# Kernel tuning notes

Measured on AMD Instinct MI355X. Metric: run time of the kernel, lower is better.

Reference implementation:

```python
"""Hybrid diffusion / flow-matching backbone: DEPTH layers of parallel head-group token mixing plus a gated ConvFFN, over latent tokens with an un-noised context prefix sharing the same weights.

Inputs: x (BATCH, SEQ, D_MODEL) latent tokens on a flattened grid (row = t // GRID_W, col = t % GRID_W);
c (BATCH, D_MODEL) per-sample conditioning; ctx (BATCH, CTX_LEN, D_MODEL) context tokens;
c_ctx (D_MODEL,) learned conditioning vector for context tokens; per-layer weights stacked on a leading DEPTH axis.
Output: (BATCH, SEQ, D_MODEL) latent stream after the final RMSNorm.
"""
import math
import jax, jax.numpy as jnp
from jax import lax

D_MODEL = 1024
BATCH = 4
SEQ = 8192
DEPTH = 4

GRID_W = 64
CTX_LEN = 256
HEAD_DIM = 64
MIX_WIDTH = D_MODEL
N_GROUPS = 4
GROUP_WIDTH = MIX_WIDTH // N_GROUPS
DIFF_HEADS = GROUP_WIDTH // HEAD_DIM
DIFF_QK_DIM = HEAD_DIM // 2
SWA_HEADS = GROUP_WIDTH // HEAD_DIM
SWA_KV_HEADS = 2
SWA_GROUP = SWA_HEADS // SWA_KV_HEADS
SWA_WINDOW = 128
SWA_BLOCK = 128
NA_HEADS = GROUP_WIDTH // HEAD_DIM
NA_ROWS_MAX = 8
NA_COLS = 16
SCONV_CH = GROUP_WIDTH
SCONV_WIDTH = 3
D_FF = 2816
FFN_CONV_WIDTH = 3
Q_BLOCK = 128
ROPE_THETA = 10000.0
EPS = 1e-6
NEG_INF = -1e30

A_Q = DIFF_HEADS * 2 * DIFF_QK_DIM
A_K = A_Q
A_V = DIFF_HEADS * HEAD_DIM
A_COLS = A_Q + A_K + A_V
B_Q = SWA_HEADS * HEAD_DIM
B_KV = SWA_KV_HEADS * HEAD_DIM
B_COLS = B_Q + 2 * B_KV
C_W = NA_HEADS * HEAD_DIM
C_COLS = 3 * C_W
D_COLS = 3 * SCONV_CH
IN_COLS = A_COLS + B_COLS + C_COLS + D_COLS


def rmsnorm(x, w):
    xf = x.astype(jnp.float32)
    y = xf * lax.rsqrt(jnp.mean(xf * xf, axis=-1, keepdims=True) + EPS)
    return (y * w.astype(jnp.float32)).astype(x.dtype)


def modulate(x, shift, scale):
    return x * (1.0 + scale) + shift


def dwconv3(x, w):
    xp = jnp.pad(x, ((0, 0), (1, 1), (0, 0)))
    return xp[:, :-2] * w[0] + xp[:, 1:-1] * w[1] + xp[:, 2:] * w[2]


def axial_rope_angles(n_tokens, dim):
    t = jnp.arange(n_tokens)
    rows = (t // GRID_W).astype(jnp.float32)
    cols = (t % GRID_W).astype(jnp.float32)
    quarter = dim // 4
    freqs = ROPE_THETA ** (-(jnp.arange(quarter, dtype=jnp.float32) / quarter))
    return rows[:, None] * freqs[None], cols[:, None] * freqs[None]


def _rot_half(x, ang):
    cos = jnp.cos(ang).astype(x.dtype)
    sin = jnp.sin(ang).astype(x.dtype)
    x1, x2 = jnp.split(x, 2, axis=-1)
    return jnp.concatenate([x1 * cos - x2 * sin, x2 * cos + x1 * sin], axis=-1)


def apply_axial_rope(x, ang_row, ang_col):
    half = x.shape[-1] // 2
    return jnp.concatenate([_rot_half(x[..., :half], ang_row), _rot_half(x[..., half:], ang_col)], axis=-1)


def merge_heads(o):
    b, h, s, d = o.shape
    return o.transpose(0, 2, 1, 3).reshape(b, s, h * d)


def diff_attention(h_l, h_c, lam_q1, lam_k1, lam_q2, lam_k2, subln_w, layer_idx, ang_row, ang_col, need_ctx):
    f32 = jnp.float32
    lambda_init = 0.8 - 0.6 * math.exp(-0.3 * layer_idx)
    lam = (jnp.exp(jnp.sum(lam_q1.astype(f32) * lam_k1.astype(f32)))
           - jnp.exp(jnp.sum(lam_q2.astype(f32) * lam_k2.astype(f32))) + lambda_init)
    scale = DIFF_QK_DIM ** -0.5

    def qkv(h):
        b, s, _ = h.shape
        q = h[..., :A_Q].reshape(b, s, DIFF_HEADS, 2, DIFF_QK_DIM).transpose(0, 2, 3, 1, 4)
        k = h[..., A_Q:A_Q + A_K].reshape(b, s, DIFF_HEADS, 2, DIFF_QK_DIM).transpose(0, 2, 3, 1, 4)
        v = h[..., A_Q + A_K:].reshape(b, s, DIFF_HEADS, HEAD_DIM).transpose(0, 2, 1, 3)
        return q, k, v

    def attend(q, k, v):
        s = jnp.einsum('bhiqd,bhikd->bhiqk', q, k).astype(f32) * scale
        p = jax.nn.softmax(s, axis=-1)
        w = (p[:, :, 0] - lam * p[:, :, 1]).astype(v.dtype)
        o = jnp.einsum('bhqk,bhkd->bhqd', w, v)
        return rmsnorm(o, subln_w) * (1.0 - lambda_init)

    ql, kl, vl = qkv(h_l)
    qc, kc, vc = qkv(h_c)
    ql = apply_axial_rope(ql, ang_row, ang_col)
    kl = apply_axial_rope(kl, ang_row, ang_col)
    k_all = jnp.concatenate([kl, kc], axis=3)
    v_all = jnp.concatenate([vl, vc], axis=2)
    b, h, _, s, d = ql.shape
    nb = s // Q_BLOCK
    qb = ql.reshape(b, h, 2, nb, Q_BLOCK, d).transpose(3, 0, 1, 2, 4, 5)
    ob = lax.map(lambda q: attend(q, k_all, v_all), qb)
    o_l = merge_heads(ob.transpose(1, 2, 0, 3, 4).reshape(b, h, s, HEAD_DIM))
    o_c = merge_heads(attend(qc, kc, vc)) if need_ctx else None
    return o_l, o_c


def window_gqa(h_l, h_c, sink, ang_row, ang_col, need_ctx):
    f32 = jnp.float32
    scale = HEAD_DIM ** -0.5
    sink_f = sink.astype(f32).reshape(SWA_KV_HEADS, SWA_GROUP)

    def qkv(h):
        b, s, _ = h.shape
        q = h[..., :B_Q].reshape(b, s, SWA_KV_HEADS, SWA_GROUP, HEAD_DIM).transpose(0, 2, 3, 1, 4)
        k = h[..., B_Q:B_Q + B_KV].reshape(b, s, SWA_KV_HEADS, HEAD_DIM).transpose(0, 2, 1, 3)
        v = h[..., B_Q + B_KV:].reshape(b, s, SWA_KV_HEADS, HEAD_DIM).transpose(0, 2, 1, 3)
        return q, k, v

    ql, kl, vl = qkv(h_l)
    qc, kc, vc = qkv(h_c)
    ql = apply_axial_rope(ql, ang_row, ang_col)
    kl = apply_axial_rope(kl, ang_row, ang_col)
    b, _, _, s, d = ql.shape
    n_ctx = kc.shape[2]
    nb = s // SWA_BLOCK
    pad = ((0, 0), (0, 0), (SWA_BLOCK, SWA_BLOCK), (0, 0))
    kp = jnp.pad(kl, pad).reshape(b, SWA_KV_HEADS, nb + 2, SWA_BLOCK, d)
    vp = jnp.pad(vl, pad).reshape(b, SWA_KV_HEADS, nb + 2, SWA_BLOCK, d)
    kband = jnp.concatenate([kp[:, :, 0:nb], kp[:, :, 1:nb + 1], kp[:, :, 2:nb + 2]], axis=3)
    vband = jnp.concatenate([vp[:, :, 0:nb], vp[:, :, 1:nb + 1], vp[:, :, 2:nb + 2]], axis=3)
    qb = ql.reshape(b, SWA_KV_HEADS, SWA_GROUP, nb, SWA_BLOCK, d)
    s_loc = jnp.einsum('bkgnqd,bknjd->bkgnqj', qb, kband).astype(f32) * scale
    blk = jnp.arange(nb)[:, None, None]
    qpos = blk * SWA_BLOCK + jnp.arange(SWA_BLOCK)[None, :, None]
    kpos = blk * SWA_BLOCK - SWA_BLOCK + jnp.arange(3 * SWA_BLOCK)[None, None, :]
    band = (jnp.abs(kpos - qpos) <= SWA_WINDOW) & (kpos >= 0) & (kpos < s)
    s_loc = jnp.where(band, s_loc, NEG_INF)
    s_ctx = jnp.einsum('bkgnqd,bkld->bkgnql', qb, kc).astype(f32) * scale
    s_snk = jnp.broadcast_to(sink_f[None, :, :, None, None, None], s_loc.shape[:-1] + (1,))
    p = jax.nn.softmax(jnp.concatenate([s_loc, s_ctx, s_snk], axis=-1), axis=-1)
    nk = 3 * SWA_BLOCK
    o = (jnp.einsum('bkgnqj,bknjd->bkgnqd', p[..., :nk].astype(vl.dtype), vband)
         + jnp.einsum('bkgnql,bkld->bkgnqd', p[..., nk:nk + n_ctx].astype(vl.dtype), vc))
    o_l = merge_heads(o.reshape(b, SWA_HEADS, s, d))
    o_c = None
    if need_ctx:
        sc = jnp.einsum('bkgqd,bkld->bkgql', qc, kc).astype(f32) * scale
        sc_snk = jnp.broadcast_to(sink_f[None, :, :, None, None], sc.shape[:-1] + (1,))
        pc = jax.nn.softmax(jnp.concatenate([sc, sc_snk], axis=-1), axis=-1)
        oc = jnp.einsum('bkgql,bkld->bkgqd', pc[..., :n_ctx].astype(vc.dtype), vc)
        o_c = merge_heads(oc.reshape(b, SWA_HEADS, n_ctx, d))
    return o_l, o_c


def neighborhood_attention(h_l, h_c, rpb, need_ctx):
    f32 = jnp.float32
    scale = HEAD_DIM ** -0.5

    def qkv(h):
        b, s, _ = h.shape
        q = h[..., :C_W].reshape(b, s, NA_HEADS, HEAD_DIM).transpose(0, 2, 1, 3)
        k = h[..., C_W:2 * C_W].reshape(b, s, NA_HEADS, HEAD_DIM).transpose(0, 2, 1, 3)
        v = h[..., 2 * C_W:].reshape(b, s, NA_HEADS, HEAD_DIM).transpose(0, 2, 1, 3)
        return q, k, v

    ql, kl, vl = qkv(h_l)
    qc, kc, vc = qkv(h_c)
    b, h, s, d = ql.shape
    n_ctx = kc.shape[2]
    rows = s // GRID_W
    kr = min(NA_ROWS_MAX, rows)
    qg = ql.reshape(b, h, rows, GRID_W, d)
    kg = kl.reshape(b, h, rows, GRID_W, d)
    vg = vl.reshape(b, h, rows, GRID_W, d)
    r = jnp.arange(rows)
    row_start = jnp.clip(r - kr // 2, 0, rows - kr)
    key_rows = row_start[:, None] + jnp.arange(kr)[None, :]
    krows = jnp.take(kg, key_rows, axis=2)
    vrows = jnp.take(vg, key_rows, axis=2)
    s_loc = jnp.einsum('bhrqd,bhrjcd->bhrqjc', qg, krows).astype(f32) * scale
    cq = jnp.arange(GRID_W)
    col_start = jnp.clip(cq - NA_COLS // 2, 0, GRID_W - NA_COLS)
    ck = jnp.arange(GRID_W)
    col_mask = (ck[None, :] >= col_start[:, None]) & (ck[None, :] < col_start[:, None] + NA_COLS)
    dr = key_rows - r[:, None]
    dc = jnp.clip(ck[None, :] - cq[:, None], -(NA_COLS - 1), NA_COLS - 1)
    bias = rpb[:, (dr + NA_ROWS_MAX - 1)[:, None, :, None], (dc + NA_COLS - 1)[None, :, None, :]]
    s_loc = jnp.where(col_mask[None, None, None, :, None, :], s_loc + bias[None].astype(f32), NEG_INF)
    s_loc = s_loc.reshape(b, h, rows, GRID_W, kr * GRID_W)
    s_ctx = jnp.einsum('bhrqd,bhld->bhrql', qg, kc).astype(f32) * scale
    p = jax.nn.softmax(jnp.concatenate([s_loc, s_ctx], axis=-1), axis=-1)
    nk = kr * GRID_W
    p_loc = p[..., :nk].reshape(b, h, rows, GRID_W, kr, GRID_W).astype(vl.dtype)
    o = (jnp.einsum('bhrqjc,bhrjcd->bhrqd', p_loc, vrows)
         + jnp.einsum('bhrql,bhld->bhrqd', p[..., nk:].astype(vl.dtype), vc))
    o_l = merge_heads(o.reshape(b, h, s, d))
    o_c = None
    if need_ctx:
        sc = jnp.einsum('bhqd,bhkd->bhqk', qc, kc).astype(f32) * scale
        pc = jax.nn.softmax(sc, axis=-1).astype(vc.dtype)
        o_c = merge_heads(jnp.einsum('bhqk,bhkd->bhqd', pc, vc))
    return o_l, o_c


def short_conv_mixer(h_l, h_c, conv_w, need_ctx):
    def run(h):
        bg = h[..., :SCONV_CH]
        cg = h[..., SCONV_CH:2 * SCONV_CH]
        xi = h[..., 2 * SCONV_CH:]
        return bg * dwconv3(cg * xi, conv_w)
    o_l = run(h_l)
    o_c = run(h_c) if need_ctx else None
    return o_l, o_c


def conv_ffn(h, w_up, conv_w, conv_b, w_down):
    u = dwconv3(h @ w_up, conv_w) + conv_b
    g, v = jnp.split(u, 2, axis=-1)
    return (jax.nn.silu(g) * v) @ w_down


def setup_inputs(seed: int = 0) -> dict:
    key = jax.random.key(seed)
    ks = jax.random.split(key, 24)
    f32 = jnp.float32
    nrm = lambda k, shape, s: jax.random.normal(k, shape, f32) * s
    return {
        "x": nrm(ks[0], (BATCH, SEQ, D_MODEL), 1.0),
        "c": nrm(ks[1], (BATCH, D_MODEL), 1.0),
        "ctx": nrm(ks[2], (BATCH, CTX_LEN, D_MODEL), 1.0),
        "c_ctx": nrm(ks[3], (D_MODEL,), 1.0),
        "norm_mix_w": 1.0 + nrm(ks[4], (DEPTH, D_MODEL), 0.01),
        "norm_ffn_w": 1.0 + nrm(ks[5], (DEPTH, D_MODEL), 0.01),
        "w_mod": nrm(ks[6], (DEPTH, D_MODEL, 6 * D_MODEL), 0.5 * D_MODEL ** -0.5),
        "b_mod": nrm(ks[7], (DEPTH, 6 * D_MODEL), 0.02),
        "w_in": nrm(ks[8], (DEPTH, D_MODEL, IN_COLS), D_MODEL ** -0.5),
        "w_out": nrm(ks[9], (DEPTH, MIX_WIDTH, D_MODEL), MIX_WIDTH ** -0.5),
        "diff_lambda_q1": nrm(ks[10], (DEPTH, DIFF_QK_DIM), 0.1),
        "diff_lambda_k1": nrm(ks[11], (DEPTH, DIFF_QK_DIM), 0.1),
        "diff_lambda_q2": nrm(ks[12], (DEPTH, DIFF_QK_DIM), 0.1),
        "diff_lambda_k2": nrm(ks[13], (DEPTH, DIFF_QK_DIM), 0.1),
        "diff_subln_w": 1.0 + nrm(ks[14], (DEPTH, HEAD_DIM), 0.01),
        "swa_sink": nrm(ks[15], (DEPTH, SWA_HEADS), 0.5),
        "na_rpb": nrm(ks[16], (DEPTH, NA_HEADS, 2 * NA_ROWS_MAX - 1, 2 * NA_COLS - 1), 0.02),
        "sconv_w": nrm(ks[17], (DEPTH, SCONV_WIDTH, SCONV_CH), SCONV_WIDTH ** -0.5),
        "ffn_w_up": nrm(ks[18], (DEPTH, D_MODEL, 2 * D_FF), D_MODEL ** -0.5),
        "ffn_conv_w": nrm(ks[19], (DEPTH, FFN_CONV_WIDTH, 2 * D_FF), FFN_CONV_WIDTH ** -0.5),
        "ffn_conv_b": nrm(ks[20], (DEPTH, 2 * D_FF), 0.02),
        "ffn_w_down": nrm(ks[21], (DEPTH, D_FF, D_MODEL), D_FF ** -0.5),
        "final_norm_w": 1.0 + nrm(ks[22], (D_MODEL,), 0.01),
    }


def reference(x, c, ctx, c_ctx, norm_mix_w, norm_ffn_w, w_mod, b_mod, w_in, w_out,
              diff_lambda_q1, diff_lambda_k1, diff_lambda_q2, diff_lambda_k2, diff_subln_w,
              swa_sink, na_rpb, sconv_w, ffn_w_up, ffn_conv_w, ffn_conv_b, ffn_w_down, final_norm_w):
    s = x.shape[1]
    ang_a_row, ang_a_col = axial_rope_angles(s, DIFF_QK_DIM)
    ang_b_row, ang_b_col = axial_rope_angles(s, HEAD_DIM)
    c_act = jax.nn.silu(c)
    cc_act = jax.nn.silu(c_ctx)
    o1 = A_COLS
    o2 = o1 + B_COLS
    o3 = o2 + C_COLS
    xl, xc = x, ctx
    for l in range(DEPTH):
        need_ctx = l < DEPTH - 1
        mod_l = (c_act @ w_mod[l] + b_mod[l])[:, None, :]
        mod_c = (cc_act @ w_mod[l] + b_mod[l])[None, None, :]
        sh1, sc1, g1, sh2, sc2, g2 = jnp.split(mod_l, 6, axis=-1)
        csh1, csc1, cg1, csh2, csc2, cg2 = jnp.split(mod_c, 6, axis=-1)
        hl = modulate(rmsnorm(xl, norm_mix_w[l]), sh1, sc1) @ w_in[l]
        hc = modulate(rmsnorm(xc, norm_mix_w[l]), csh1, csc1) @ w_in[l]
        oa_l, oa_c = diff_attention(hl[..., :o1], hc[..., :o1], diff_lambda_q1[l], diff_lambda_k1[l],
                                    diff_lambda_q2[l], diff_lambda_k2[l], diff_subln_w[l], l,
                                    ang_a_row, ang_a_col, need_ctx)
        ob_l, ob_c = window_gqa(hl[..., o1:o2], hc[..., o1:o2], swa_sink[l], ang_b_row, ang_b_col, need_ctx)
        oc_l, oc_c = neighborhood_attention(hl[..., o2:o3], hc[..., o2:o3], na_rpb[l], need_ctx)
        od_l, od_c = short_conv_mixer(hl[..., o3:], hc[..., o3:], sconv_w[l], need_ctx)
        yl = jnp.concatenate([oa_l, ob_l, oc_l, od_l], axis=-1) @ w_out[l]
        xl = xl + g1 * yl
        fl = modulate(rmsnorm(xl, norm_ffn_w[l]), sh2, sc2)
        xl = xl + g2 * conv_ffn(fl, ffn_w_up[l], ffn_conv_w[l], ffn_conv_b[l], ffn_w_down[l])
        if need_ctx:
            yc = jnp.concatenate([oa_c, ob_c, oc_c, od_c], axis=-1) @ w_out[l]
            xc = xc + cg1 * yc
            fc = modulate(rmsnorm(xc, norm_ffn_w[l]), csh2, csc2)
            xc = xc + cg2 * conv_ffn(fc, ffn_w_up[l], ffn_conv_w[l], ffn_conv_b[l], ffn_w_down[l])
    return rmsnorm(xl, final_norm_w)
```

## Files before the change

kernel.hip:

```cpp
#include <hip/hip_runtime.h>
#include <hip/hip_cooperative_groups.h>
#include <cstdio>
#include <cstdint>
namespace cg = cooperative_groups;

#ifndef MK_MULTI
#define MK_MULTI 0
#endif

#ifndef REP_IN
#define REP_IN 1
#endif
#ifndef REP_UP
#define REP_UP 1
#endif
#ifndef REP_A
#define REP_A 1
#endif
#ifndef REP_OD
#define REP_OD 1
#endif
#ifndef REP_P
#define REP_P 1
#endif
#ifndef REP_M
#define REP_M 1
#endif

__device__ __forceinline__ int pg8_ltid() { int t = threadIdx.x; asm volatile("" : "+v"(t)); return t; }
namespace pg8 {
#define PG8_LAS __attribute__((address_space(3)))
typedef unsigned short bf16_t;
typedef short bf16x8 __attribute__((ext_vector_type(8)));
typedef float f32x4 __attribute__((ext_vector_type(4)));
typedef unsigned u32x4 __attribute__((ext_vector_type(4)));
constexpr int BM = 256, BK = 64, HALF = 128, HTB = HALF * BK * 2  , STAGE_BYTES = 8 * HTB, NXCD = 8, WGM = 8;

__host__ __device__ __forceinline__ int lds_byte(int r, int c) { const int st = (r >> 4) * 2 + (c >> 5), rr = r & 15, cc = c & 31, ob = rr * 64 + cc * 2; return st * 1024 + (ob ^ (((ob >> 9) & 1) << 5)); }
__host__ __device__ __forceinline__ void stage_rc(int b, int& R, int& C) { const int st = b / 1024, sb = b % 1024, swz = sb ^ (((sb >> 9) & 1) << 5); R = (st >> 1) * 16 + swz / 64; C = (st & 1) * 32 + (swz % 64) / 2; }
__host__ __device__ __forceinline__ int perm32(int rho) { const int n = rho >> 4, i = rho & 15; return 8 * (i >> 2) + 4 * n + (i & 3); }

struct Unit { int pm, pn; };
struct Gemm { const bf16_t* A; const bf16_t* Bt; int M, N, K, ldk; };

struct StaticOrder {
    int nM, nN, nwg, G, c;
    __host__ __device__ void init(int M, int N, int G_, int c_) { nM = M / BM; nN = N / BM; nwg = nM * nN; G = G_; c = c_; }
    __host__ __device__ bool next(int i, Unit& u) const {
        const long L = (long)i * G + c; if (L >= nwg) return false;
        int wgid = (int)L; { const int q = nwg / NXCD, r = nwg % NXCD, xcd = wgid % NXCD, off = wgid / NXCD; wgid = (xcd < r ? xcd * (q + 1) : r * (q + 1) + (xcd - r) * q) + off; }
        const int nig = WGM * nN, gid = wgid / nig, fm = gid * WGM, gsz = (nM - fm) < WGM ? (nM - fm) : WGM;
        u.pm = fm + ((wgid % nig) % gsz); u.pn = (wgid % nig) / gsz; return true;
    }
    __device__ __forceinline__ void a_ready(const Unit&) const {}
    __device__ __forceinline__ void done(const Unit&) const {}
};

__device__ __forceinline__ unsigned cvt_pk_bf16(float lo, float hi) { unsigned r; asm volatile("v_cvt_pk_bf16_f32 %0, %1, %2" : "=v"(r) : "v"(lo), "v"(hi)); return r; }
typedef unsigned u32x2 __attribute__((ext_vector_type(2)));

struct OneUnit {
    Unit u;
    __device__ __forceinline__ bool next(int i, Unit& o) const { if (i != 0) return false; o = u; return true; }
    __device__ __forceinline__ void a_ready(const Unit&) const {}
    __device__ __forceinline__ void done(const Unit&) const {}
};

struct EpiInProj {
    static constexpr bool PERM = false, AFTER_DRAIN = false;
    bf16_t* H; const float* tabA; const float* tabB;
    __device__ __forceinline__ void operator()(const f32x4 (&acc)[2][2][4][2], const Unit& u, int wr, int wc, int fr, int fq) const {
        const int pn = u.pn; const bool latent = u.pm < 128;
        const float scale = (pn == 0) ? 0.17677669529663687f * 1.4426950408889634f : ((pn == 3 || pn == 5) ? 0.125f * 1.4426950408889634f : 1.0f);
#pragma unroll
        for (int bj = 0; bj < 2; ++bj) {
            int mode = (pn == 0 || pn == 1) ? 1 : ((pn == 3 || (pn == 4 && bj == 0)) ? 2 : 0);
            if (!latent) mode = 0;
#ifdef TEST_NOROPE
            mode = 0;
#endif
#pragma unroll
            for (int ai = 0; ai < 2; ++ai)
#pragma unroll
                for (int m = 0; m < 4; ++m) {
                    const int r = u.pm * BM + ai * HALF + wr * 64 + m * 16 + fr;
                    f32x4 v0 = acc[ai][bj][m][0], v1 = acc[ai][bj][m][1];
                    if (mode != 0) {
                        const int t = r & 8191, trow = t >> 6, tcol = t & 63;
                        const float* tp;
                        if (mode == 1) { const int pos = (fq < 2) ? trow : tcol; tp = tabA + (pos * 8 + 4 * (fq & 1)) * 2; }
                        else { const int pos = (wc & 1) ? tcol : trow; tp = tabB + (pos * 16 + 4 * fq) * 2; }
                        const f32x4 cs0 = *(const f32x4*)tp, cs1 = *(const f32x4*)(tp + 4);
                        const float c0 = cs0[0], s0 = cs0[1], c1 = cs0[2], s1 = cs0[3], c2 = cs1[0], s2 = cs1[1], c3 = cs1[2], s3 = cs1[3];
                        f32x4 a = v0, b = v1;
                        v0[0] = a[0] * c0 - b[0] * s0; v1[0] = b[0] * c0 + a[0] * s0;
                        v0[1] = a[1] * c1 - b[1] * s1; v1[1] = b[1] * c1 + a[1] * s1;
                        v0[2] = a[2] * c2 - b[2] * s2; v1[2] = b[2] * c2 + a[2] * s2;
                        v0[3] = a[3] * c3 - b[3] * s3; v1[3] = b[3] * c3 + a[3] * s3;
                    }
                    v0 = v0 * scale; v1 = v1 * scale;
                    bf16_t* rowp = H + (size_t)r * 2816 + pn * BM + bj * HALF + wc * 32 + 4 * fq;
                    u32x2 w0, w1; w0.x = cvt_pk_bf16(v0[0], v0[1]); w0.y = cvt_pk_bf16(v0[2], v0[3]); w1.x = cvt_pk_bf16(v1[0], v1[1]); w1.y = cvt_pk_bf16(v1[2], v1[3]);
                    *(u32x2*)rowp = w0; *(u32x2*)(rowp + 16) = w1;
                }
        }
    }
};

struct EpiRes {
    static constexpr bool PERM = false, AFTER_DRAIN = false;
    const float* baseL; const float* baseC; float* outL; float* outC; const float* modl; int goff;
    __device__ __forceinline__ void operator()(const f32x4 (&acc)[2][2][4][2], const Unit& u, int wr, int wc, int fr, int fq) const {
        const bool ctx = u.pm >= 128; const int slot = ctx ? 4 : (u.pm >> 5);
        const int row0 = (ctx ? (u.pm - 128) : u.pm) * BM + wr * 64 + fr;
        const float* bp = ctx ? baseC : baseL; float* op = ctx ? outC : outL;
        const int col0 = u.pn * BM + wc * 32 + 4 * fq;
        f32x4 gv[2][2];
#pragma unroll
        for (int bj = 0; bj < 2; ++bj)
#pragma unroll
            for (int n = 0; n < 2; ++n) gv[bj][n] = *(const f32x4*)(modl + slot * 6144 + goff + col0 + bj * HALF + n * 16);
#pragma unroll
        for (int ai = 0; ai < 2; ++ai)
#pragma unroll
            for (int m = 0; m < 4; ++m) {
                const size_t off = (size_t)(row0 + ai * HALF + m * 16) * 1024 + col0;
#pragma unroll
                for (int bj = 0; bj < 2; ++bj)
#pragma unroll
                    for (int n = 0; n < 2; ++n) {
                        const f32x4 bs = *(const f32x4*)(bp + off + bj * HALF + n * 16);
                        *(f32x4*)(op + off + bj * HALF + n * 16) = bs + gv[bj][n] * acc[ai][bj][m][n];
                    }
                asm volatile("" ::: "memory");
            }
    }
};

struct EpiSlab {
    static constexpr bool PERM = false, AFTER_DRAIN = false;
    float* slab; const float* gate;
    __device__ __forceinline__ void operator()(const f32x4 (&acc)[2][2][4][2], const Unit& u, int wr, int wc, int fr, int fq) const {
        const int row0 = u.pm * BM + wr * 64 + fr, col0 = u.pn * BM + wc * 32 + 4 * fq;
#pragma unroll
        for (int bj = 0; bj < 2; ++bj)
#pragma unroll
            for (int n = 0; n < 2; ++n) {
                const f32x4 gv = *(const f32x4*)(gate + col0 + bj * HALF + n * 16);
#pragma unroll
                for (int ai = 0; ai < 2; ++ai)
#pragma unroll
                    for (int m = 0; m < 4; ++m)
                        *(f32x4*)(slab + (size_t)(row0 + ai * HALF + m * 16) * 1024 + col0 + bj * HALF + n * 16) = gv * acc[ai][bj][m][n];
            }
    }
};

struct EpiUpConv {
    static constexpr bool PERM = false, AFTER_DRAIN = true;
    bf16_t* ACT; const float* cw; const float* cb;
    static constexpr int TP = 520;
    __device__ __forceinline__ void fused(f32x4 (&acc)[2][2][4][2], const Unit& u, int wr, int wc, int fr, int fq, PG8_LAS unsigned char* lds, int wid, int lane) const {
#pragma unroll
        for (int ai = 0; ai < 2; ++ai)
#pragma unroll
            for (int m = 0; m < 4; ++m) {
                const int row = ai * HALF + wr * 64 + m * 16 + fr;
#pragma unroll
                for (int bj = 0; bj < 2; ++bj)
#pragma unroll
                    for (int n = 0; n < 2; ++n) {
                        const f32x4 v = acc[ai][bj][m][n]; u32x2 w; w.x = cvt_pk_bf16(v[0], v[1]); w.y = cvt_pk_bf16(v[2], v[3]);
                        *(PG8_LAS u32x2*)(lds + row * TP + (bj * HALF + wc * 32 + n * 16 + 4 * fq) * 2) = w;
                    }
            }
        const int tid = wid * 64 + lane, ch = tid & 15;
        const int gcol = u.pn * 128 + ch * 8;
        float wg[3][8], wv[3][8], bg[8], bv[8];
#pragma unroll
        for (int k = 0; k < 3; ++k) {
            const f32x4 a0 = *(const f32x4*)(cw + k * 5632 + gcol), a1 = *(const f32x4*)(cw + k * 5632 + gcol + 4);
            const f32x4 b0 = *(const f32x4*)(cw + k * 5632 + 2816 + gcol), b1 = *(const f32x4*)(cw + k * 5632 + 2816 + gcol + 4);
#pragma unroll
            for (int e = 0; e < 4; ++e) { wg[k][e] = a0[e]; wg[k][4 + e] = a1[e]; wv[k][e] = b0[e]; wv[k][4 + e] = b1[e]; }
        }
        {
            const f32x4 a0 = *(const f32x4*)(cb + gcol), a1 = *(const f32x4*)(cb + gcol + 4), b0 = *(const f32x4*)(cb + 2816 + gcol), b1 = *(const f32x4*)(cb + 2816 + gcol + 4);
#pragma unroll
            for (int e = 0; e < 4; ++e) { bg[e] = a0[e]; bg[4 + e] = a1[e]; bv[e] = b0[e]; bv[4 + e] = b1[e]; }
        }
        int seqlen, rowbase, ti;
        if (u.pm < 132) { const int s = u.pm / 33; ti = u.pm - s * 33; seqlen = 8192; rowbase = s * 8192; }
        else { const int q = u.pm - 132; const int s = q >> 1; ti = q & 1; seqlen = 256; rowbase = 32768 + s * 256; }
        asm volatile("s_waitcnt lgkmcnt(0)" ::: "memory"); __builtin_amdgcn_s_barrier(); asm volatile("" ::: "memory");
        for (int it = tid; it < 254 * 16; it += 512) {
            const int j = 1 + (it >> 4); const int t = 254 * ti - 1 + j;
            if (t < seqlen) {
                float g[8], v[8];
#pragma unroll
                for (int e = 0; e < 8; ++e) { g[e] = bg[e]; v[e] = bv[e]; }
#pragma unroll
                for (int k = 0; k < 3; ++k) {
                    const PG8_LAS unsigned char* rp = lds + (j - 1 + k) * TP + ch * 16;
                    const u32x2 g0 = *(const PG8_LAS u32x2*)rp, g1 = *(const PG8_LAS u32x2*)(rp + 8);
                    const u32x2 v0 = *(const PG8_LAS u32x2*)(rp + 256), v1 = *(const PG8_LAS u32x2*)(rp + 264);
                    const unsigned gw[4] = {g0.x, g0.y, g1.x, g1.y}, vw[4] = {v0.x, v0.y, v1.x, v1.y};
#pragma unroll
                    for (int e = 0; e < 4; ++e) {
                        g[2 * e] += wg[k][2 * e] * __uint_as_float(gw[e] << 16); g[2 * e + 1] += wg[k][2 * e + 1] * __uint_as_float(gw[e] & 0xffff0000u);
                        v[2 * e] += wv[k][2 * e] * __uint_as_float(vw[e] << 16); v[2 * e + 1] += wv[k][2 * e + 1] * __uint_as_float(vw[e] & 0xffff0000u);
                    }
                }
                float o[8];
#pragma unroll
                for (int e = 0; e < 8; ++e) o[e] = g[e] / (1.f + __expf(-g[e])) * v[e];
                u32x4 w; w.x = cvt_pk_bf16(o[0], o[1]); w.y = cvt_pk_bf16(o[2], o[3]); w.z = cvt_pk_bf16(o[4], o[5]); w.w = cvt_pk_bf16(o[6], o[7]);
                *(u32x4*)(ACT + (size_t)(rowbase + t) * 2816 + gcol) = w;
            }
        }
        asm volatile("s_waitcnt lgkmcnt(0)" ::: "memory"); __builtin_amdgcn_s_barrier(); asm volatile("" ::: "memory");
    }
};
template <class Epi, class Sched, bool ALIGN_EPI = false, bool SP2 = false>
__device__ __forceinline__ void gemm_phase(PG8_LAS unsigned char* lds, const Gemm g, const Sched& S, const Epi& E) {
    const int tid = pg8_ltid(), wid = __builtin_amdgcn_readfirstlane(tid >> 6), lane = tid & 63, wr = wid >> 2, wc = wid & 3, fr = lane & 15, fq = lane >> 4;
    const int K = g.ldk, nt = g.K / BK;
    unsigned voffA[2], voffB[2];
#pragma unroll
    for (int i = 0; i < 2; ++i) { int R, C; stage_rc(tid * 16 + i * 8192, R, C); const int Rb = Epi::PERM ? ((R & ~31) + perm32(R & 31)) : R;
        voffA[i] = (unsigned)(R * K + C) * 2u; voffB[i] = (unsigned)(Rb * K + C) * 2u; }
    const size_t kstep = (size_t)(BK * 2);
    const size_t hstep = (size_t)HALF * K * 2;
    const size_t tstep = 2 * hstep;
    const unsigned ldsw = (unsigned)wid * 1024u;
    const int aoff = lds_byte(wr * 64 + fr, fq * 8), boff = lds_byte(wc * 32 + fr, fq * 8);
#define PG8_SA(b, h) (((b) * 2 + (h)) * HTB)
#define PG8_SB(b, h) ((4 + (b) * 2 + (h)) * HTB)
#define PG8_STAGE(bufoff, gbase, voff) do { _Pragma("unroll") for (int _i = 0; _i < 2; ++_i) \
        __builtin_amdgcn_global_load_lds((const unsigned*)((const char*)(gbase) + (voff)[_i]), (PG8_LAS unsigned*)(lds + (bufoff) + ldsw + _i * 8192), 16, 0, 0); } while (0)
#define PG8_LDA(dst, b, h) do { _Pragma("unroll") for (int m = 0; m < 4; ++m) _Pragma("unroll") for (int k = 0; k < 2; ++k) dst[m][k] = *(const PG8_LAS bf16x8*)(lds + PG8_SA(b, h) + aoff + m * 2048 + k * 1024); } while (0)
#define PG8_LDB(dst, b, h) do { _Pragma("unroll") for (int n = 0; n < 2; ++n) _Pragma("unroll") for (int k = 0; k < 2; ++k) dst[n][k] = *(const PG8_LAS bf16x8*)(lds + PG8_SB(b, h) + boff + n * 2048 + k * 1024); } while (0)
#define PG8_MMA(ai, bj, At, Bt) do { __builtin_amdgcn_s_setprio(1); _Pragma("unroll") for (int m = 0; m < 4; ++m) _Pragma("unroll") for (int n = 0; n < 2; ++n) _Pragma("unroll") for (int k = 0; k < 2; ++k) \
        acc[ai][bj][m][n] = __builtin_amdgcn_mfma_f32_16x16x32_bf16(Bt[n][k], At[m][k], acc[ai][bj][m][n], 0, 0, 0); __builtin_amdgcn_s_setprio(0); } while (0)
#define PG8_WAIT_V(n) asm volatile("s_waitcnt vmcnt(" #n ")" ::: "memory")
#define PG8_WAIT_L(n) asm volatile("s_waitcnt lgkmcnt(" #n ")" ::: "memory")
#define PG8_BAR __builtin_amdgcn_s_barrier()
#define PG8_SCHED __builtin_amdgcn_sched_barrier(0)
    Unit cur, nxt; int ui = 0;
    if (!S.next(0, cur)) return;
    f32x4 acc[2][2][4][2];
#pragma unroll
    for (int a = 0; a < 2; ++a)
#pragma unroll
        for (int b = 0; b < 2; ++b)
#pragma unroll
            for (int m = 0; m < 4; ++m)
#pragma unroll
                for (int n = 0; n < 2; ++n) acc[a][b][m][n] = (f32x4){0.f, 0.f, 0.f, 0.f};
    bf16x8 At[4][2], B0[2][2], B1[2][2];
    const char* cA = (const char*)g.A + (size_t)cur.pm * tstep; const char* cB = (const char*)g.Bt + (size_t)cur.pn * tstep;
    S.a_ready(cur);
    if constexpr (SP2) {
        PG8_STAGE(PG8_SB(0, 0), cB, voffB); PG8_STAGE(PG8_SB(0, 1), cB + hstep, voffB); PG8_STAGE(PG8_SA(0, 0), cA, voffA); PG8_STAGE(PG8_SA(0, 1), cA + hstep, voffA);
        if (wr == 1) PG8_BAR;
        PG8_WAIT_V(2); PG8_BAR;
        PG8_STAGE(PG8_SB(1, 0), cB + kstep, voffB); PG8_STAGE(PG8_SA(1, 0), cA + kstep, voffA); PG8_STAGE(PG8_SB(1, 1), cB + hstep + kstep, voffB);
        PG8_WAIT_V(6); PG8_BAR;
    } else {
        PG8_STAGE(PG8_SB(0, 0), cB, voffB); PG8_STAGE(PG8_SA(0, 0), cA, voffA); PG8_STAGE(PG8_SB(0, 1), cB + hstep, voffB); PG8_STAGE(PG8_SA(0, 1), cA + hstep, voffA);
        if (wr == 1) PG8_BAR;
        PG8_WAIT_V(4); PG8_BAR;
        PG8_STAGE(PG8_SB(1, 0), cB + kstep, voffB); PG8_STAGE(PG8_SA(1, 0), cA + kstep, voffA); PG8_STAGE(PG8_SB(1, 1), cB + hstep + kstep, voffB);
        PG8_WAIT_V(6); PG8_BAR;
    }
    for (;;) {
        const bool has_next = S.next(ui + 1, nxt);
        const char* nA = has_next ? (const char*)g.A + (size_t)nxt.pm * tstep : cA; const char* nB = has_next ? (const char*)g.Bt + (size_t)nxt.pn * tstep : cB;
        for (int t = 0; t < nt; t += 2) {
            const bool last = (t == nt - 2);
            const char* a1 = cA + (size_t)(t + 1) * kstep;
            const char* a2 = last ? nA : cA + (size_t)(t + 2) * kstep; const char* b2 = last ? nB : cB + (size_t)(t + 2) * kstep;
            const char* a3 = a2 + kstep; const char* b3 = b2 + kstep;
            if (last && has_next) S.a_ready(nxt);
            if constexpr (SP2) {
            PG8_LDB(B0, 0, 0); PG8_LDB(B1, 0, 1); PG8_SCHED; PG8_LDA(At, 0, 0); PG8_STAGE(PG8_SA(1, 1), a1 + hstep, voffA);
            PG8_WAIT_V(8); PG8_WAIT_L(0); PG8_BAR; PG8_MMA(0, 0, At, B0); PG8_MMA(0, 1, At, B1); PG8_BAR; PG8_SCHED;
            PG8_LDA(At, 0, 1); PG8_STAGE(PG8_SB(0, 0), b2, voffB); PG8_STAGE(PG8_SB(0, 1), b2 + hstep, voffB); PG8_STAGE(PG8_SA(0, 0), a2, voffA);
            PG8_WAIT_V(8); PG8_WAIT_L(0); PG8_BAR; PG8_MMA(1, 0, At, B0); PG8_MMA(1, 1, At, B1); PG8_BAR; PG8_SCHED;
            PG8_LDB(B0, 1, 0); PG8_LDB(B1, 1, 1); PG8_SCHED; PG8_LDA(At, 1, 0); PG8_STAGE(PG8_SA(0, 1), a2 + hstep, voffA);
            PG8_WAIT_V(8); PG8_WAIT_L(0); PG8_BAR; PG8_MMA(0, 0, At, B0); PG8_MMA(0, 1, At, B1); PG8_BAR; PG8_SCHED;
            PG8_LDA(At, 1, 1); PG8_STAGE(PG8_SB(1, 0), b3, voffB); PG8_STAGE(PG8_SB(1, 1), b3 + hstep, voffB); PG8_STAGE(PG8_SA(1, 0), a3, voffA);
            PG8_WAIT_V(8); PG8_WAIT_L(0); PG8_BAR; PG8_MMA(1, 0, At, B0); PG8_MMA(1, 1, At, B1); PG8_BAR; PG8_SCHED;
            } else {
            PG8_LDB(B0, 0, 0); PG8_SCHED; PG8_LDA(At, 0, 0); PG8_STAGE(PG8_SA(1, 1), a1 + hstep, voffA);
            PG8_WAIT_L(8); PG8_BAR; PG8_WAIT_L(0); PG8_MMA(0, 0, At, B0); PG8_BAR; PG8_SCHED;
            PG8_LDB(B1, 0, 1); PG8_STAGE(PG8_SB(0, 0), b2, voffB);
            PG8_BAR; PG8_WAIT_L(0); PG8_MMA(0, 1, At, B1); PG8_BAR;
            PG8_LDA(At, 0, 1); PG8_STAGE(PG8_SA(0, 0), a2, voffA);
            PG8_BAR; PG8_WAIT_L(0); PG8_MMA(1, 0, At, B0); PG8_BAR; PG8_SCHED;
            PG8_STAGE(PG8_SB(0, 1), b2 + hstep, voffB);
            PG8_WAIT_V(6); PG8_BAR; PG8_MMA(1, 1, At, B1); PG8_BAR;
            PG8_LDB(B0, 1, 0); PG8_SCHED; PG8_LDA(At, 1, 0); PG8_STAGE(PG8_SA(0, 1), a2 + hstep, voffA);
            PG8_WAIT_L(8); PG8_BAR; PG8_WAIT_L(0); PG8_MMA(0, 0, At, B0); PG8_BAR; PG8_SCHED;
            PG8_LDB(B1, 1, 1); PG8_STAGE(PG8_SB(1, 0), b3, voffB);
            PG8_BAR; PG8_WAIT_L(0); PG8_MMA(0, 1, At, B1); PG8_BAR;
            PG8_LDA(At, 1, 1); PG8_STAGE(PG8_SA(1, 0), a3, voffA);
            PG8_BAR; PG8_WAIT_L(0); PG8_MMA(1, 0, At, B0); PG8_BAR; PG8_SCHED;
            PG8_STAGE(PG8_SB(1, 1), b3 + hstep, voffB);
            PG8_WAIT_V(6); PG8_BAR; PG8_MMA(1, 1, At, B1); PG8_BAR;
            }
        }
        if constexpr (ALIGN_EPI) { if (wr == 0) PG8_BAR; }
        if constexpr (!Epi::AFTER_DRAIN) { E(acc, cur, wr, wc, fr, fq); S.done(cur); }
        if (!has_next) break;
#pragma unroll
        for (int a = 0; a < 2; ++a)
#pragma unroll
            for (int b = 0; b < 2; ++b)
#pragma unroll
                for (int m = 0; m < 4; ++m)
#pragma unroll
                    for (int n = 0; n < 2; ++n) acc[a][b][m][n] = (f32x4){0.f, 0.f, 0.f, 0.f};
        cur = nxt; cA = nA; cB = nB; ++ui;
        if constexpr (ALIGN_EPI) { if (wr == 1) PG8_BAR; }
    }
    PG8_WAIT_V(0);
    if constexpr (!ALIGN_EPI) { if (wr == 0) PG8_BAR; }
    PG8_BAR;
    if constexpr (Epi::AFTER_DRAIN) { E.fused(acc, cur, wr, wc, fr, fq, lds, wid, lane); S.done(cur); }
#undef PG8_SA
#undef PG8_SB
#undef PG8_STAGE
#undef PG8_LDA
#undef PG8_LDB
#undef PG8_MMA
#undef PG8_WAIT_V
#undef PG8_WAIT_L
#undef PG8_BAR
#undef PG8_SCHED
}
}
#define LAS __attribute__((address_space(3)))
typedef unsigned short bf16_t;
typedef short bf16x8 __attribute__((ext_vector_type(8)));
typedef short s16x4 __attribute__((ext_vector_type(4)));
typedef float f32x4 __attribute__((ext_vector_type(4)));
typedef float f32x16 __attribute__((ext_vector_type(16)));
typedef unsigned u32x4 __attribute__((ext_vector_type(4)));
typedef unsigned u32x2 __attribute__((ext_vector_type(2)));

constexpr int DM = 1024, NB = 4, SEQ = 8192, DEPTH = 4, CTXL = 256;
constexpr int ML = NB * SEQ, MC = NB * CTXL, MT = ML + MC;
constexpr int INC = 2816, DFF = 2816, UPC = 5632;
constexpr int NMX_L = NB * 33, NMX_ALL = NB * 33 + NB * 2;
constexpr float LOG2E = 1.4426950408889634f;

constexpr size_t MiB = 1u << 20;
constexpr size_t WS_MOD = 1 * MiB;
constexpr size_t WS_MODP = 2 * MiB;
constexpr size_t WS_TAB = 10 * MiB;
constexpr size_t WS_XC = 11 * MiB;
constexpr size_t WS_W = 16 * MiB;
constexpr size_t W_LAYER = 24 * MiB, W_OUT_OFF = (size_t)2816 * 1024 * 2, W_UP_OFF = W_OUT_OFF + (size_t)1024 * 1024 * 2, W_DN_OFF = W_UP_OFF + (size_t)5632 * 1024 * 2;
constexpr size_t WS_XN = 112 * MiB;
constexpr size_t WS_O = 182 * MiB;
constexpr size_t WS_H = 248 * MiB;
constexpr size_t WS_END = WS_H + (size_t)MT * 2816 * 2;
static_assert(W_DN_OFF + (size_t)1024 * 2816 * 2 <= W_LAYER, "weights per layer");
static_assert(WS_XN + (size_t)NMX_ALL * 256 * 1024 * 2 <= WS_O && WS_O + (size_t)MT * 1024 * 2 <= WS_H && WS_END <= 512 * MiB, "ws map");

constexpr int RING_BYTES = 135168;
constexpr int LDS_BYTES = 147456;

__device__ __forceinline__ unsigned pkbf(float lo, float hi) { unsigned r; asm volatile("v_cvt_pk_bf16_f32 %0, %1, %2" : "=v"(r) : "v"(lo), "v"(hi)); return r; }
__device__ __forceinline__ float bflo(unsigned w) { return __uint_as_float(w << 16); }
__device__ __forceinline__ float bfhi(unsigned w) { return __uint_as_float(w & 0xffff0000u); }
__device__ __forceinline__ float wave_sum(float v, int lane) {
#pragma unroll
    for (int o = 1; o < 64; o <<= 1) v += __int_as_float(__builtin_amdgcn_ds_bpermute((lane ^ o) << 2, __float_as_int(v)));
    return v;
}
__device__ __forceinline__ float xhalf_max(float v) { auto rr = __builtin_amdgcn_permlane32_swap(__float_as_uint(v), __float_as_uint(v), false, false); return fmaxf(__uint_as_float(rr[0]), __uint_as_float(rr[1])); }
__device__ __forceinline__ float xhalf_sum(float v) { auto rr = __builtin_amdgcn_permlane32_swap(__float_as_uint(v), __float_as_uint(v), false, false); return __uint_as_float(rr[0]) + __uint_as_float(rr[1]); }

namespace att {
constexpr int KP = 144, VP = 136;
constexpr int L_KS = 0, L_VT = 64 * KP, L_RPB = L_VT + 64 * VP, L_END = L_RPB + 2048;
__device__ __forceinline__ int crow(int r, int h) { return (r & 3) + 8 * (r >> 2) + 4 * h; }

struct TileRegs { u32x4 k, v; };
__device__ __forceinline__ void tile_gload(TileRegs& R, const bf16_t* H, int krow, int kcol, int vcol, int tid) {
    const int key = tid >> 3, ch = tid & 7;
    const bf16_t* p = H + (size_t)(krow + key) * INC;
    R.k = *(const u32x4*)(p + kcol + 8 * ch); R.v = *(const u32x4*)(p + vcol + 8 * ch);
}
__device__ __forceinline__ void tile_swrite(const TileRegs& R, LAS unsigned char* lds, int tid) {
    const int key = tid >> 3, ch = tid & 7;
    *(LAS u32x4*)(lds + L_KS + key * KP + ch * 16) = R.k;
    LAS unsigned short* vt = (LAS unsigned short*)(lds + L_VT);
#pragma unroll
    for (int j = 0; j < 4; ++j) { const unsigned w = R.v[j]; vt[(8 * ch + 2 * j) * (VP / 2) + key] = (unsigned short)(w & 0xffffu); vt[(8 * ch + 2 * j + 1) * (VP / 2) + key] = (unsigned short)(w >> 16); }
}
template <int KS0, int NKS>
__device__ __forceinline__ f32x16 qk_block(const LAS unsigned char* lds, int kb, int r32, int hh, const bf16x8 (&qf)[4]) {
    f32x16 s = {0.f, 0.f, 0.f, 0.f, 0.f, 0.f, 0.f, 0.f, 0.f, 0.f, 0.f, 0.f, 0.f, 0.f, 0.f, 0.f};
#pragma unroll
    for (int ks = KS0; ks < KS0 + NKS; ++ks) {
        const bf16x8 kf = *(const LAS bf16x8*)(lds + L_KS + (kb * 32 + r32) * KP + ks * 32 + hh * 16);
        s = __builtin_amdgcn_mfma_f32_32x32x16_bf16(kf, qf[ks], s, 0, 0, 0);
    }
    return s;
}
__device__ __forceinline__ void softmax_pv(f32x16 (&s)[2], float& m, float& l, f32x16 (&O)[2], const LAS unsigned char* lds, int r32, int hh) {
    float mx = s[0][0];
#pragma unroll
    for (int r = 1; r < 16; ++r) mx = fmaxf(mx, s[0][r]);
#pragma unroll
    for (int r = 0; r < 16; ++r) mx = fmaxf(mx, s[1][r]);
    mx = xhalf_max(mx);
    __builtin_amdgcn_sched_barrier(0);
    const float mn = fmaxf(m, mx);
    const float alpha = __builtin_amdgcn_exp2f(m - mn);
    m = mn; l *= alpha;
#pragma unroll
    for (int r = 0; r < 16; ++r) { O[0][r] *= alpha; O[1][r] *= alpha; }
    float ps = 0.f;
#pragma unroll
    for (int kb = 0; kb < 2; ++kb)
#pragma unroll
        for (int r = 0; r < 16; ++r) { const float p = __builtin_amdgcn_exp2f(s[kb][r] - mn); s[kb][r] = p; ps += p; }
    l += ps;
    __builtin_amdgcn_sched_barrier(0);
#pragma unroll
    for (int kb = 0; kb < 2; ++kb)
#pragma unroll
        for (int sk = 0; sk < 2; ++sk) {
            __builtin_amdgcn_sched_barrier(0);
            u32x4 pw; pw.x = pkbf(s[kb][8 * sk + 0], s[kb][8 * sk + 1]); pw.y = pkbf(s[kb][8 * sk + 2], s[kb][8 * sk + 3]);
            pw.z = pkbf(s[kb][8 * sk + 4], s[kb][8 * sk + 5]); pw.w = pkbf(s[kb][8 * sk + 6], s[kb][8 * sk + 7]);
            const bf16x8 pf = __builtin_bit_cast(bf16x8, pw);
#pragma unroll
            for (int dvb = 0; dvb < 2; ++dvb) {
                const LAS unsigned char* a = lds + L_VT + (dvb * 32 + r32) * VP + (kb * 32 + 16 * sk + 4 * hh) * 2;
                const s16x4 lo = *(const LAS s16x4*)a, hi = *(const LAS s16x4*)(a + 16);
                const bf16x8 vf = {lo[0], lo[1], lo[2], lo[3], hi[0], hi[1], hi[2], hi[3]};
                O[dvb] = __builtin_amdgcn_mfma_f32_32x32x16_bf16(vf, pf, O[dvb], 0, 0, 0);
            }
        }
}
__device__ __forceinline__ void store_o(const f32x16 (&o)[2], bf16_t* orow, int hh) {
#pragma unroll
    for (int dvb = 0; dvb < 2; ++dvb)
#pragma unroll
        for (int g = 0; g < 4; ++g) {
            u32x2 w; w.x = pkbf(o[dvb][4 * g], o[dvb][4 * g + 1]); w.y = pkbf(o[dvb][4 * g + 2], o[dvb][4 * g + 3]);
            *(u32x2*)(orow + dvb * 32 + 8 * g + 4 * hh) = w;
        }
}

constexpr int A_KP = 144, A_VP = 192, A_VOFF = 64 * A_KP, A_BUF = A_VOFF + 64 * A_VP;
constexpr float ATHR = 10.f;
typedef short v4i16_t __attribute__((ext_vector_type(4)));
__device__ __forceinline__ s16x4 vtr(const LAS unsigned char* p) { return __builtin_bit_cast(s16x4, __builtin_amdgcn_ds_read_tr16_b64_v4i16((LAS v4i16_t*)p)); }
__device__ __forceinline__ void tileA_swrite(const TileRegs& R, LAS unsigned char* buf, int tid) {
    const int key = tid >> 3, ch = tid & 7;
    *(LAS u32x4*)(buf + key * A_KP + ch * 16) = R.k;
    *(LAS u32x4*)(buf + A_VOFF + key * A_VP + ch * 16) = R.v;
}
__device__ __forceinline__ float max16(const f32x16& s) {
    float a = fmaxf(fmaxf(s[0], s[1]), s[2]), b = fmaxf(fmaxf(s[3], s[4]), s[5]), c = fmaxf(fmaxf(s[6], s[7]), s[8]), d = fmaxf(fmaxf(s[9], s[10]), s[11]);
    a = fmaxf(fmaxf(a, s[12]), s[13]); b = fmaxf(fmaxf(b, s[14]), s[15]);
    return fmaxf(fmaxf(a, b), fmaxf(c, d));
}
__device__ __forceinline__ float expsum16(f32x16& s) {
    float a = 0.f, b = 0.f, c = 0.f, d = 0.f;
#pragma unroll
    for (int r = 0; r < 16; r += 4) {
        s[r] = __builtin_amdgcn_exp2f(s[r]); s[r + 1] = __builtin_amdgcn_exp2f(s[r + 1]); s[r + 2] = __builtin_amdgcn_exp2f(s[r + 2]); s[r + 3] = __builtin_amdgcn_exp2f(s[r + 3]);
        a += s[r]; b += s[r + 1]; c += s[r + 2]; d += s[r + 3];
    }
    return (a + b) + (c + d);
}
__device__ __forceinline__ bf16x8 packp(const f32x16& s, int sk) {
    u32x4 pw; pw.x = pkbf(s[8 * sk + 0], s[8 * sk + 1]); pw.y = pkbf(s[8 * sk + 2], s[8 * sk + 3]); pw.z = pkbf(s[8 * sk + 4], s[8 * sk + 5]); pw.w = pkbf(s[8 * sk + 6], s[8 * sk + 7]);
    return __builtin_bit_cast(bf16x8, pw);
}
__device__ __forceinline__ void exp16(f32x16& s) {
#pragma unroll
    for (int r = 0; r < 16; ++r) s[r] = __builtin_amdgcn_exp2f(s[r]);
}
constexpr float AREF = 20.f, AGUARD = 60.f;
template <bool CTXQ>
__device__ __forceinline__ void unit_A(LAS unsigned char* lds, const bf16_t* H, bf16_t* Ob, int b, int h, int qb, float lam, float ofac, const float* subw) {
    const int tid = pg8_ltid(), lane = tid & 63, r32 = lane & 31, hh = lane >> 5, wid = tid >> 6;
    const int qrow = CTXQ ? (ML + b * CTXL + wid * 32 + r32) : (b * SEQ + qb * 256 + wid * 32 + r32);
    const int qcol = h * 64, kcol = 256 + h * 64, vcol = 512 + h * 64;
    const int NT = CTXQ ? 4 : 132;
    f32x16 O1[2], O2[2], L1, L2;
#pragma unroll
    for (int r = 0; r < 16; ++r) { O1[0][r] = 0.f; O1[1][r] = 0.f; O2[0][r] = 0.f; O2[1][r] = 0.f; L1[r] = 0.f; L2[r] = 0.f; }
    float mref1 = 0.f, mref2 = 0.f; bool have = false;
    const bf16x8 ones = {0x3F80, 0x3F80, 0x3F80, 0x3F80, 0x3F80, 0x3F80, 0x3F80, 0x3F80};
    const int voff = A_VOFF + (4 * hh + ((lane & 15) >> 2)) * A_VP + (((lane >> 4) & 1) * 16 + (lane & 3) * 4) * 2;
    const int krow0 = CTXQ ? (ML + b * CTXL) : (b * SEQ);
    LAS unsigned char* qs = lds + 2 * A_BUF + (wid * 32 + r32) * A_KP + hh * 16;
    TileRegs R;
    __syncthreads();
#pragma unroll
    for (int ks = 0; ks < 4; ++ks) *(LAS bf16x8*)(qs + ks * 32) = *(const bf16x8*)(H + (size_t)qrow * INC + qcol + 16 * ks + 8 * hh);
    tile_gload(R, H, krow0, kcol, vcol, tid);
    tileA_swrite(R, lds, tid);
    tile_gload(R, H, krow0 + 64, kcol, vcol, tid);
    __syncthreads();
    for (int t = 0; t < NT; ++t) {
        LAS unsigned char* cur = lds + (t & 1) * A_BUF;
        if (t + 1 < NT) tileA_swrite(R, lds + ((t + 1) & 1) * A_BUF, tid);
        if (__builtin_expect(__any((L1[0] > 1.152921504606846976e18f) || (L2[0] > 1.152921504606846976e18f)) != 0, 0)) {
            const float sc = 8.673617379884035e-19f;
#pragma unroll
            for (int r = 0; r < 16; ++r) { O1[0][r] *= sc; O1[1][r] *= sc; O2[0][r] *= sc; O2[1][r] *= sc; L1[r] *= sc; L2[r] *= sc; }
            mref1 += AGUARD; mref2 += AGUARD; have = true;
        }
        f32x16 S1[2], S2[2];
        {
            const bf16x8 q0 = *(const LAS bf16x8*)(qs), q1 = *(const LAS bf16x8*)(qs + 32), q2 = *(const LAS bf16x8*)(qs + 64), q3 = *(const LAS bf16x8*)(qs + 96);
            const f32x16 z = {0.f, 0.f, 0.f, 0.f, 0.f, 0.f, 0.f, 0.f, 0.f, 0.f, 0.f, 0.f, 0.f, 0.f, 0.f, 0.f};
#pragma unroll
            for (int kb = 0; kb < 2; ++kb) {
                const LAS unsigned char* kp = cur + (kb * 32 + r32) * A_KP + hh * 16;
                const bf16x8 k0 = *(const LAS bf16x8*)(kp), k1 = *(const LAS bf16x8*)(kp + 32), k2 = *(const LAS bf16x8*)(kp + 64), k3 = *(const LAS bf16x8*)(kp + 96);
                S1[kb] = __builtin_amdgcn_mfma_f32_32x32x16_bf16(k0, q0, z, 0, 0, 0);
                S2[kb] = __builtin_amdgcn_mfma_f32_32x32x16_bf16(k2, q2, z, 0, 0, 0);
                S1[kb] = __builtin_amdgcn_mfma_f32_32x32x16_bf16(k1, q1, S1[kb], 0, 0, 0);
                S2[kb] = __builtin_amdgcn_mfma_f32_32x32x16_bf16(k3, q3, S2[kb], 0, 0, 0);
            }
        }
        if (t == 0) {
            const float mx1 = xhalf_max(fmaxf(max16(S1[0]), max16(S1[1]))), mx2 = xhalf_max(fmaxf(max16(S2[0]), max16(S2[1])));
            if (__any((fabsf(mx1) > AREF) || (fabsf(mx2) > AREF)) != 0) { mref1 = mx1; mref2 = mx2; have = true; }
        }
        if (__builtin_expect(have, 0)) {
#pragma unroll
            for (int r = 0; r < 16; ++r) { S1[0][r] -= mref1; S1[1][r] -= mref1; S2[0][r] -= mref2; S2[1][r] -= mref2; }
        }
        if (t + 2 < NT) { const int tn = t + 2; const int krow = CTXQ ? (krow0 + 64 * tn) : (tn < 128 ? b * SEQ + 64 * tn : ML + b * CTXL + 64 * (tn - 128)); tile_gload(R, H, krow, kcol, vcol, tid); }
#pragma unroll
        for (int kb = 0; kb < 2; ++kb) {
            exp16(S1[kb]); exp16(S2[kb]);
#pragma unroll
            for (int sk = 0; sk < 2; ++sk) {
                const bf16x8 p1 = packp(S1[kb], sk), p2 = packp(S2[kb], sk);
                L1 = __builtin_amdgcn_mfma_f32_32x32x16_bf16(ones, p1, L1, 0, 0, 0);
                L2 = __builtin_amdgcn_mfma_f32_32x32x16_bf16(ones, p2, L2, 0, 0, 0);
#pragma unroll
                for (int dvb = 0; dvb < 2; ++dvb) {
                    const LAS unsigned char* a = cur + voff + (kb * 32 + 16 * sk) * A_VP + dvb * 64;
                    const s16x4 lo = vtr(a), hi = vtr(a + 8 * A_VP);
                    const bf16x8 vf = {lo[0], lo[1], lo[2], lo[3], hi[0], hi[1], hi[2], hi[3]};
                    O1[dvb] = __builtin_amdgcn_mfma_f32_32x32x16_bf16(vf, p1, O1[dvb], 0, 0, 0);
                    O2[dvb] = __builtin_amdgcn_mfma_f32_32x32x16_bf16(vf, p2, O2[dvb], 0, 0, 0);
                }
            }
        }
        __syncthreads();
    }
    const float i1 = 1.f / L1[0], i2 = lam / L2[0];
    float ss = 0.f;
#pragma unroll
    for (int dvb = 0; dvb < 2; ++dvb)
#pragma unroll
        for (int r = 0; r < 16; ++r) { const float o = O1[dvb][r] * i1 - O2[dvb][r] * i2; O1[dvb][r] = o; ss += o * o; }
    ss = xhalf_sum(ss);
    const float rn = rsqrtf(ss * (1.f / 64.f) + 1e-6f) * ofac;
#pragma unroll
    for (int dvb = 0; dvb < 2; ++dvb)
#pragma unroll
        for (int g = 0; g < 4; ++g) {
            const f32x4 w = *(const f32x4*)(subw + dvb * 32 + 8 * g + 4 * hh);
#pragma unroll
            for (int e = 0; e < 4; ++e) O1[dvb][4 * g + e] *= rn * w[e];
        }
    store_o(O1, Ob + (size_t)qrow * DM + h * 64, hh);
}

template <int MODE> __device__ __forceinline__ int tile_row_f(int t, int b, int lo, int nloc) {
    if (MODE == 1) return (t < nloc) ? (b * SEQ + 64 * (lo + t)) : (ML + b * CTXL + 64 * (t - nloc));
    if (MODE == 2) return (t < 4) ? (ML + b * CTXL + 64 * t) : (b * SEQ + 64 * (lo + t - 4));
    return ML + b * CTXL + 64 * t;
}
template <int MODE>
__device__ __forceinline__ void unit_BC(LAS unsigned char* lds, const bf16_t* H, bf16_t* Ob, int b, int hd, int blk, const float* sink_l, const float* rpb_l) {
    const int tid = pg8_ltid(), lane = tid & 63, r32 = lane & 31, hh = lane >> 5, wid = tid >> 6;
    int qrow, qcol, kcol, vcol, ocol, qpos = 0, r_w = 0, qc = 0, lo = 0, nloc = 0;
    float m = -INFINITY, l = 0.f;
    if (MODE == 1) {
        const int g = wid >> 2, head = hd * 2 + g; qpos = 128 * blk + 32 * (wid & 3) + r32; qrow = b * SEQ + qpos;
        qcol = 768 + head * 64; kcol = 1024 + hd * 64; vcol = 1152 + hd * 64; ocol = 256 + head * 64;
        lo = 2 * blk - 2; if (lo < 0) lo = 0; int hi = 2 * blk + 3; if (hi > 127) hi = 127; nloc = hi - lo + 1;
        m = sink_l[head] * LOG2E; l = (hh == 0) ? 1.f : 0.f;
    } else if (MODE == 3) {
        const int head = hd * 2 + blk; qrow = ML + b * CTXL + wid * 32 + r32;
        qcol = 768 + head * 64; kcol = 1024 + hd * 64; vcol = 1152 + hd * 64; ocol = 256 + head * 64;
        m = sink_l[head] * LOG2E; l = (hh == 0) ? 1.f : 0.f;
    } else if (MODE == 2) {
        r_w = 4 * blk + (wid >> 1); qc = 32 * (wid & 1) + r32; qrow = b * SEQ + r_w * 64 + qc;
        qcol = 1280 + hd * 64; kcol = 1536 + hd * 64; vcol = 1792 + hd * 64; ocol = 512 + hd * 64;
        int a0 = 4 * blk - 4; if (a0 < 0) a0 = 0; if (a0 > 120) a0 = 120; int a3 = 4 * blk + 3 - 4; if (a3 < 0) a3 = 0; if (a3 > 120) a3 = 120;
        lo = a0; nloc = a3 + 7 - a0 + 1;
    } else {
        qrow = ML + b * CTXL + wid * 32 + r32;
        qcol = 1280 + hd * 64; kcol = 1536 + hd * 64; vcol = 1792 + hd * 64; ocol = 512 + hd * 64;
    }
    bf16x8 qf[4];
#pragma unroll
    for (int ks = 0; ks < 4; ++ks) qf[ks] = *(const bf16x8*)(H + (size_t)qrow * INC + qcol + 16 * ks + 8 * hh);
    f32x16 O[2];
#pragma unroll
    for (int r = 0; r < 16; ++r) { O[0][r] = 0.f; O[1][r] = 0.f; }
    const int NT = 4 + nloc;
    int rs = 0;
    if (MODE == 2) { rs = r_w - 4; if (rs < 0) rs = 0; if (rs > 120) rs = 120; }
    const LAS float* rpbs = (const LAS float*)(lds + L_RPB);
    TileRegs R;
    tile_gload(R, H, tile_row_f<MODE>(0, b, lo, nloc), kcol, vcol, tid);
    for (int t = 0; t < NT; ++t) {
        __syncthreads();
        tile_swrite(R, lds, tid);
        if (MODE == 2 && t == 0) { for (int i = tid; i < 465; i += 512) ((LAS float*)(lds + L_RPB))[i] = rpb_l[hd * 465 + i] * LOG2E; }
        __syncthreads();
        if (t + 1 < NT) tile_gload(R, H, tile_row_f<MODE>(t + 1, b, lo, nloc), kcol, vcol, tid);
        bool active = true; int kr = 0;
        if (MODE == 2 && t >= 4) { kr = lo + t - 4; active = (kr >= rs) && (kr < rs + 8); }
        if (active) {
            f32x16 s[2]; s[0] = qk_block<0, 4>(lds, 0, r32, hh, qf); s[1] = qk_block<0, 4>(lds, 1, r32, hh, qf);
            if (MODE == 1 && t < nloc) {
                const int kbase = 64 * (lo + t) - qpos;
#pragma unroll
                for (int kb = 0; kb < 2; ++kb)
#pragma unroll
                    for (int r = 0; r < 16; ++r) { const int d = kbase + kb * 32 + crow(r, hh); if (d > 128 || d < -128) s[kb][r] = -INFINITY; }
            }
            if (MODE == 2 && t >= 4) {
                int cs = qc - 8; if (cs < 0) cs = 0; if (cs > 48) cs = 48;
                const int bbase = (kr - r_w + 7) * 31 + 15 - qc;
#pragma unroll
                for (int kb = 0; kb < 2; ++kb)
#pragma unroll
                    for (int r = 0; r < 16; ++r) {
                        const int kc = kb * 32 + crow(r, hh);
                        const bool ok = (kc >= cs) && (kc < cs + 16);
                        int bi = bbase + kc; bi = ok ? bi : 0;
                        const float bias = rpbs[bi];
                        s[kb][r] = ok ? (s[kb][r] + bias) : -INFINITY;
                    }
            }
            softmax_pv(s, m, l, O, lds, r32, hh);
        }
    }
    l = xhalf_sum(l);
    const float il = 1.f / l;
#pragma unroll
    for (int r = 0; r < 16; ++r) { O[0][r] *= il; O[1][r] *= il; }
    store_o(O, Ob + (size_t)qrow * DM + ocol, hh);
}
}
__device__ __forceinline__ float silu_f(float v) { return v / (1.f + __expf(-v)); }

__device__ __forceinline__ int wrow_map(int type, int n) {
    if (type == 1) { if (n < 512) { const int p = n & 31, blk = p >> 3; const int np = (blk == 1) ? p + 8 : ((blk == 2) ? p - 8 : p); return (n & ~31) + np; } return n; }
    if (type == 2) { const int half = (n >= 2816) ? 1 : 0; const int j = n - half * 2816; return (j >> 7) * 256 + half * 128 + (j & 127); }
    return n;
}
__device__ __forceinline__ void transpose_item(const float* W, int K, int N, bf16_t* WT, int type, LAS float* scr, int item, int lane) {
    const int nblk = N / 32, kb = item / nblk, nb = item - kb * nblk, k0 = 64 * kb, n0 = 32 * nb;
#pragma unroll 8
    for (int i = 0; i < 32; ++i) { const int kk = 2 * i + (lane >> 5); scr[kk * 33 + (lane & 31)] = W[(size_t)(k0 + kk) * N + n0 + (lane & 31)]; }
    asm volatile("s_waitcnt lgkmcnt(0)" ::: "memory");
    const int c = lane & 7;
#pragma unroll
    for (int j = 0; j < 4; ++j) {
        const int n = (lane >> 3) + 8 * j; const LAS float* s = scr + (8 * c) * 33 + n;
        u32x4 o; o.x = pkbf(s[0 * 33], s[1 * 33]); o.y = pkbf(s[2 * 33], s[3 * 33]); o.z = pkbf(s[4 * 33], s[5 * 33]); o.w = pkbf(s[6 * 33], s[7 * 33]);
        *(u32x4*)(WT + (size_t)wrow_map(type, n0 + n) * K + k0 + 8 * c) = o;
    }
    asm volatile("s_waitcnt lgkmcnt(0)" ::: "memory");
}

__device__ __forceinline__ void sincos_f(float x, float& c, float& s) {
    const float k = rintf(x * 0.636619772f);
    float r = fmaf(-k, 1.57079625129699707031f, x); r = fmaf(-k, 7.54978941586159635335e-08f, r);
    const float r2 = r * r;
    const float sr = r * (1.f + r2 * (-1.f / 6 + r2 * (1.f / 120 + r2 * (-1.f / 5040 + r2 * (1.f / 362880)))));
    const float cr = 1.f + r2 * (-0.5f + r2 * (1.f / 24 + r2 * (-1.f / 720 + r2 * (1.f / 40320 + r2 * (-1.f / 3628800)))));
    const int q = ((int)k) & 3;
    s = (q == 0) ? sr : (q == 1) ? cr : (q == 2) ? -sr : -cr;
    c = (q == 0) ? cr : (q == 1) ? -sr : (q == 2) ? -cr : sr;
}

__device__ __forceinline__ void norm_mod_row(const float* src, const float* nw, const float* sh, const float* sc, bf16_t* dst, int lane, const float* slab = nullptr, int nslab = 0, float* xout = nullptr) {
    u32x2* o8 = (u32x2*)dst + lane;
    if (src == nullptr) {
#pragma unroll
        for (int j = 0; j < 4; ++j) o8[64 * j] = (u32x2){0u, 0u};
        return;
    }
    const f32x4* xr = (const f32x4*)src + lane;
    f32x4 v[4]; float s = 0.f;
#pragma unroll
    for (int j = 0; j < 4; ++j) v[j] = xr[64 * j];
    for (int p = 0; p < nslab; ++p) {
        const f32x4* sr = (const f32x4*)(slab + (size_t)p * 1024 * 1024) + lane;
#pragma unroll
        for (int j = 0; j < 4; ++j) v[j] += sr[64 * j];
    }
    if (xout != nullptr) {
#pragma unroll
        for (int j = 0; j < 4; ++j) ((f32x4*)xout + lane)[64 * j] = v[j];
    }
#pragma unroll
    for (int j = 0; j < 4; ++j) s += (v[j][0] * v[j][0] + v[j][1] * v[j][1]) + (v[j][2] * v[j][2] + v[j][3] * v[j][3]);
    const float rstd = rsqrtf(wave_sum(s, lane) * (1.f / 1024.f) + 1e-6f);
#pragma unroll
    for (int j = 0; j < 4; ++j) {
        const int k = 4 * (64 * j + lane);
        const f32x4 w = *(const f32x4*)(nw + k), a = *(const f32x4*)(sc + k), d = *(const f32x4*)(sh + k);
        f32x4 y;
#pragma unroll
        for (int e = 0; e < 4; ++e) y[e] = (v[j][e] * rstd * w[e]) * (1.f + a[e]) + d[e];
        u32x2 p; p.x = pkbf(y[0], y[1]); p.y = pkbf(y[2], y[3]);
        o8[64 * j] = p;
    }
}

#define XB_TMO      128
#define XB_XCNT(j)  (256  + 64 * (j))
#define XB_XSUB(j)  (1280 + 64 * (j))
#define XB_XGEN(j)  (2304 + 64 * (j))
#define XB_TOP      3328
#define XB_TOPGEN   3392
#define XCD_BAR_WORDS 3456
#define XB_SPIN_CAP (1u << 18)

__device__ __forceinline__ unsigned xb_ld(unsigned* p)              { return __hip_atomic_load(p, __ATOMIC_RELAXED, __HIP_MEMORY_SCOPE_AGENT); }
__device__ __forceinline__ unsigned xb_add(unsigned* p, unsigned v) { return __hip_atomic_fetch_add(p, v, __ATOMIC_RELAXED, __HIP_MEMORY_SCOPE_AGENT); }
__device__ __forceinline__ unsigned xb_xcc_id() { return (unsigned)__builtin_amdgcn_s_getreg((3 << 11) | 20) & 0xFu; }
#define XB_SPIN(cond, bar) do { unsigned _sp = 0; while (cond) { __builtin_amdgcn_s_sleep(1); \
    if ((++_sp & 255u) == 0u) { if (xb_ld(&(bar)[XB_TMO])) break; if (_sp > XB_SPIN_CAP) { atomicAdd(&(bar)[XB_TMO], 1u); break; } } } } while (0)

struct XcdBarrier {
    unsigned* bar; unsigned x;
    volatile LAS unsigned* st;
};

__device__ __forceinline__ XcdBarrier xcd_barrier_post(unsigned* bar, volatile LAS unsigned* st) {
    XcdBarrier b; b.bar = bar; b.x = xb_xcc_id(); b.st = st;
    if (threadIdx.x == 0) (void)xb_add(&bar[XB_XCNT(b.x)], 1u);
    return b;
}
__device__ __forceinline__ void xcd_barrier_complete(unsigned* bar, unsigned x, unsigned& nloc, unsigned& nx) {
    const unsigned G = gridDim.x * gridDim.y * gridDim.z;
    unsigned sum, cnt, mine, sp = 0u;
    for (;;) {
        sum = 0u; cnt = 0u; mine = 0u;
#pragma unroll
        for (unsigned j = 0; j < 16; ++j) { const unsigned c = xb_ld(&bar[XB_XCNT(j)]); sum += c; cnt += (c > 0u) ? 1u : 0u; mine = (j == x) ? c : mine; }
        if (sum == G) break;
        __builtin_amdgcn_s_sleep(1);
        if ((++sp & 255u) == 0u) { if (xb_ld(&bar[XB_TMO])) break; if (sp > XB_SPIN_CAP) { atomicAdd(&bar[XB_TMO], 1u); break; } }
    }
    nloc = mine > 0u ? mine : 1u; nx = cnt > 0u ? cnt : 1u;
}

__device__ __forceinline__ void xcd_barrier(const XcdBarrier& b) {
    asm volatile("s_waitcnt vmcnt(0)" ::: "memory");
    __syncthreads();
    if (threadIdx.x == 0) {
        unsigned* bar = b.bar;
        __builtin_amdgcn_s_waitcnt(0);
        unsigned nloc = b.st[0], nx = b.st[1];
        if (nloc == 0u) { xcd_barrier_complete(bar, b.x, nloc, nx); b.st[0] = nloc; b.st[1] = nx; }
        const unsigned old = xb_add(&bar[XB_XSUB(b.x)], 1u);
        const unsigned gen = old / nloc;
        if (old + 1u == (gen + 1u) * nloc) {
            __builtin_amdgcn_fence(__ATOMIC_RELEASE, "agent");
            asm volatile("s_waitcnt vmcnt(0)" ::: "memory");
            const unsigned og = xb_add(&bar[XB_TOP], 1u);
            const unsigned tg = og / nx;
            if (og + 1u == (tg + 1u) * nx) xb_add(&bar[XB_TOPGEN], 1u);
            else XB_SPIN(xb_ld(&bar[XB_TOPGEN]) == tg, bar);
            __builtin_amdgcn_fence(__ATOMIC_ACQUIRE, "agent");
            xb_add(&bar[XB_XGEN(b.x)], 1u);
            asm volatile("s_waitcnt vmcnt(0)" ::: "memory");
        } else {
            XB_SPIN(xb_ld(&bar[XB_XGEN(b.x)]) == gen, bar);
            __builtin_amdgcn_fence(__ATOMIC_ACQUIRE, "agent");
            asm volatile("s_waitcnt vmcnt(0)" ::: "memory");
        }
    }
    __syncthreads();
}

struct Args { const float* in[23]; float* out; unsigned char* ws; int ph_lo, ph_hi, coop, pad; };
typedef const __attribute__((address_space(4))) Args* KArgs;
__device__ __forceinline__ KArgs kargs() { KArgs p = (KArgs)__builtin_amdgcn_kernarg_segment_ptr(); asm volatile("" : "+s"(p)); return p; }
constexpr int N_PHASES = 2 + 7 * DEPTH + 1;

__global__ void __launch_bounds__(512, 2) fwd_kernel(Args a) {
    extern __shared__ __attribute__((aligned(16))) unsigned char lds_raw[];
    LAS unsigned char* lds = (LAS unsigned char*)lds_raw;
    volatile LAS unsigned* bar_st = (volatile LAS unsigned*)(lds + RING_BYTES + 64);
    if (threadIdx.x < 2) bar_st[threadIdx.x] = 0u;
    __syncthreads();
    if (kargs()->coop) (void)xcd_barrier_post((unsigned*)kargs()->ws, bar_st);
    const int ph_lo = kargs()->ph_lo, ph_hi = kargs()->ph_hi;
    for (int ph = ph_lo; ph < ph_hi; ++ph) {
        KArgs ka = kargs();
        const int tid = pg8_ltid(), lane = tid & 63, wave = __builtin_amdgcn_readfirstlane(tid >> 6);
        int G = gridDim.x, bx = blockIdx.x; asm volatile("" : "+s"(G), "+s"(bx));
        const int vcu = (G % 8 == 0) ? (bx % 8) * (G / 8) + bx / 8 : bx;
        const int gw = vcu * 8 + wave, NGW = G * 8;
        unsigned char* ws = ka->ws;
        float* MOD = (float*)(ws + WS_MOD); float* MODP = (float*)(ws + WS_MODP);
        float* tabA = (float*)(ws + WS_TAB); float* tabB = tabA + 128 * 8 * 2;
        float* XCA = (float*)(ws + WS_XC); float* XCB = (float*)(ws + WS_MODP);
        bf16_t* XN = (bf16_t*)(ws + WS_XN); bf16_t* Ob = (bf16_t*)(ws + WS_O); bf16_t* Hb = (bf16_t*)(ws + WS_H); bf16_t* ACT = Hb;
        float* XL = ka->out;
        if (ph == 0) {
          for (int rep = 0; rep < REP_P; ++rep) {
            const float* w_mod = ka->in[6]; const float* c_in = ka->in[1]; const float* cctx_in = ka->in[3];
            for (int it = gw; it < 1536; it += NGW) {
                const int ks = it & 15, cgp = (it >> 4) % 24, l = it / 384;
                const int n0 = cgp * 256 + lane * 4;
                f32x4 acc[5];
#pragma unroll
                for (int s = 0; s < 5; ++s) acc[s] = (f32x4){0.f, 0.f, 0.f, 0.f};
                const float* wp = w_mod + ((size_t)l * 1024 + ks * 64) * 6144 + n0;
                for (int kk = 0; kk < 64; ++kk) {
                    const int k = ks * 64 + kk;
                    const f32x4 w = *(const f32x4*)(wp + (size_t)kk * 6144);
#pragma unroll
                    for (int s = 0; s < 4; ++s) acc[s] += silu_f(c_in[s * 1024 + k]) * w;
                    acc[4] += silu_f(cctx_in[k]) * w;
                }
#pragma unroll
                for (int s = 0; s < 5; ++s) *(f32x4*)(MODP + ((size_t)(ks * 4 + l) * 5 + s) * 6144 + n0) = acc[s];
            }
            LAS float* scr = (LAS float*)(lds + wave * 16384);
            for (int it = gw; it < 4 * 6144; it += NGW) {
                const int l = it / 6144; int r = it - l * 6144;
                unsigned char* wl = ws + WS_W + (size_t)l * W_LAYER;
                if (r < 1408) { transpose_item(ka->in[8] + (size_t)l * 1024 * 2816, 1024, 2816, (bf16_t*)wl, 1, scr, r, lane); continue; } r -= 1408;
                if (r < 512) { transpose_item(ka->in[9] + (size_t)l * 1024 * 1024, 1024, 1024, (bf16_t*)(wl + W_OUT_OFF), 0, scr, r, lane); continue; } r -= 512;
                if (r < 2816) { transpose_item(ka->in[18] + (size_t)l * 1024 * 5632, 1024, 5632, (bf16_t*)(wl + W_UP_OFF), 2, scr, r, lane); continue; } r -= 2816;
                transpose_item(ka->in[21] + (size_t)l * 2816 * 1024, 2816, 1024, (bf16_t*)(wl + W_DN_OFF), 0, scr, r, lane);
            }
            for (int idx = vcu * 512 + tid; idx < 3072; idx += G * 512) {
                int pos, i; float e;
                if (idx < 1024) { pos = idx >> 3; i = idx & 7; e = (float)i * 0.125f; } else { const int j = idx - 1024; pos = j >> 4; i = j & 15; e = (float)i * 0.0625f; }
                const float freq = exp2f(-e * 13.287712379549449f);
                const float ang = (float)pos * freq;
                float cc, ss; sincos_f(ang, cc, ss);
                float* tp = (idx < 1024) ? (tabA + idx * 2) : (tabB + (idx - 1024) * 2);
                tp[0] = cc; tp[1] = ss;
            }
          }
        } else if (ph == 1) {
            const float* b_mod = ka->in[7];
            for (int idx = vcu * 512 + tid; idx < 4 * 5 * 6144; idx += G * 512) {
                const int l = idx / 30720, n = idx % 6144;
                float s = b_mod[l * 6144 + n];
#pragma unroll
                for (int ks = 0; ks < 16; ++ks) s += MODP[(size_t)ks * 122880 + idx];
                MOD[idx] = s;
            }
        } else if (ph == N_PHASES - 1) {
            const float* fw = ka->in[22];
            for (int m = gw; m < ML; m += NGW) {
                f32x4* xr = (f32x4*)(XL + (size_t)m * DM) + lane;
                f32x4 v[4]; float s = 0.f;
#pragma unroll
                for (int j = 0; j < 4; ++j) { v[j] = xr[64 * j]; s += (v[j][0] * v[j][0] + v[j][1] * v[j][1]) + (v[j][2] * v[j][2] + v[j][3] * v[j][3]); }
                const float rstd = rsqrtf(wave_sum(s, lane) * (1.f / 1024.f) + 1e-6f);
#pragma unroll
                for (int j = 0; j < 4; ++j) { const f32x4 w = *(const f32x4*)(fw + 4 * (64 * j + lane)); xr[64 * j] = v[j] * rstd * w; }
            }
        } else {
            const int l = (ph - 2) / 7, k = (ph - 2) % 7;
            const bool need_ctx = l < DEPTH - 1;
            const float* modl = MOD + (size_t)l * 5 * 6144;
            unsigned char* wl = ws + WS_W + (size_t)l * W_LAYER;
            const float* srcL = (l == 0) ? ka->in[0] : XL;
            if (k == 0) {
                const float* nw = ka->in[4] + l * 1024;
                for (int rep = 0; rep < REP_M; ++rep) for (int m = gw; m < MT; m += NGW) {
                    const bool lat = m < ML; const int slot = lat ? (m >> 13) : 4;
                    if (lat) norm_mod_row(srcL + (size_t)m * DM, nw, modl + slot * 6144, modl + slot * 6144 + 1024, XN + (size_t)m * DM, lane);
                    else {
                        const size_t ro = (size_t)(m - ML) * DM;
                        norm_mod_row((l == 0 ? ka->in[2] : (const float*)XCB) + ro, nw, modl + slot * 6144, modl + slot * 6144 + 1024, XN + (size_t)m * DM, lane,
                                     (const float*)Ob + ro, (l == 0) ? 0 : 11, XCA + ro);
                    }
                }
            } else if (k == 1) {
                pg8::Gemm g{XN, (const bf16_t*)wl, MT, INC, DM, DM}; pg8::StaticOrder S; S.init(MT, INC, G, bx);
                pg8::EpiInProj E{Hb, tabA, tabB};
#ifndef DIS_IN
                for (int rep = 0; rep < REP_IN; ++rep) pg8::gemm_phase<pg8::EpiInProj, pg8::StaticOrder, true, true>(lds, g, S, E);
#endif
            } else if (k == 2) {
                float lam, ofac;
                {
                    float d1 = 0.f, d2 = 0.f;
                    for (int i = 0; i < 32; ++i) { d1 += ka->in[10][l * 32 + i] * ka->in[11][l * 32 + i]; d2 += ka->in[12][l * 32 + i] * ka->in[13][l * 32 + i]; }
                    const float li = 0.8f - 0.6f * expf(-0.3f * (float)l);
                    lam = expf(d1) - expf(d2) + li; ofac = 1.f - li;
                }
                const float* subw = ka->in[14] + l * 64; const float* sink_l = ka->in[15] + l * 4; const float* rpb_l = ka->in[16] + (size_t)l * 4 * 465;
#ifndef DIS_A
                for (int rep = 0; rep < REP_A; ++rep) for (int u = vcu; u < 512; u += G) att::unit_A<false>(lds, Hb, Ob, u >> 7, (u >> 5) & 3, u & 31, lam, ofac, subw);
#endif
#ifndef DIS_B
                for (int rep = 0; rep < REP_M; ++rep) for (int u = vcu; u < 512; u += G) att::unit_BC<1>(lds, Hb, Ob, u >> 7, (u >> 6) & 1, u & 63, sink_l, rpb_l);
#endif
#ifndef DIS_C
                for (int rep = 0; rep < REP_M; ++rep) for (int u = vcu; u < 512; u += G) att::unit_BC<2>(lds, Hb, Ob, u >> 7, (u >> 5) & 3, u & 31, sink_l, rpb_l);
#endif
#ifndef DIS_CTX
                if (need_ctx) {
                    for (int rep = 0; rep < REP_M; ++rep) for (int u = vcu; u < 48; u += G) {
                        const int kind = u >> 4, bh = u & 15;
                        if (kind == 0) att::unit_A<true>(lds, Hb, Ob, bh >> 2, bh & 3, 0, lam, ofac, subw);
                        else if (kind == 1) att::unit_BC<3>(lds, Hb, Ob, bh >> 2, (bh >> 1) & 1, bh & 1, sink_l, rpb_l);
                        else att::unit_BC<4>(lds, Hb, Ob, bh >> 2, bh & 3, 0, sink_l, rpb_l);
                    }
                }
#endif
                {
                    const float* cwl = ka->in[17] + (size_t)l * 3 * 256;
                    const int rows = need_ctx ? MT : ML;
                    for (int rep = 0; rep < REP_M; ++rep) for (int idx = vcu * 512 + tid; idx < rows * 32; idx += G * 512) {
                        const int row = idx >> 5, c0 = (idx & 31) * 8;
                        int t, len; if (row < ML) { t = row & 8191; len = SEQ; } else { t = (row - ML) & 255; len = CTXL; }
                        const bf16_t* hp = Hb + (size_t)row * INC + 2048 + c0;
                        const u32x4 bg = *(const u32x4*)hp, cg1 = *(const u32x4*)(hp + 256), xi1 = *(const u32x4*)(hp + 512);
                        u32x4 cg0 = {0u, 0u, 0u, 0u}, xi0 = cg0, cg2 = cg0, xi2 = cg0;
                        if (t > 0) { cg0 = *(const u32x4*)(hp - INC + 256); xi0 = *(const u32x4*)(hp - INC + 512); }
                        if (t < len - 1) { cg2 = *(const u32x4*)(hp + INC + 256); xi2 = *(const u32x4*)(hp + INC + 512); }
                        float w0[8], w1[8], w2[8];
#pragma unroll
                        for (int e = 0; e < 8; ++e) { w0[e] = cwl[c0 + e]; w1[e] = cwl[256 + c0 + e]; w2[e] = cwl[512 + c0 + e]; }
                        u32x4 ow;
#pragma unroll
                        for (int e = 0; e < 4; ++e) {
                            const float ylo = w0[2 * e] * bflo(cg0[e]) * bflo(xi0[e]) + w1[2 * e] * bflo(cg1[e]) * bflo(xi1[e]) + w2[2 * e] * bflo(cg2[e]) * bflo(xi2[e]);
                            const float yhi = w0[2 * e + 1] * bfhi(cg0[e]) * bfhi(xi0[e]) + w1[2 * e + 1] * bfhi(cg1[e]) * bfhi(xi1[e]) + w2[2 * e + 1] * bfhi(cg2[e]) * bfhi(xi2[e]);
                            ow[e] = pkbf(bflo(bg[e]) * ylo, bfhi(bg[e]) * yhi);
                        }
                        *(u32x4*)(Ob + (size_t)row * DM + 768 + c0) = ow;
                    }
                }
                __syncthreads();
            } else if (k == 4) {
                const float* nw = ka->in[5] + l * 1024;
                const int nrows = (need_ctx ? NMX_ALL : NMX_L) * 256;
                for (int rep = 0; rep < REP_M; ++rep) for (int e = gw; e < nrows; e += NGW) {
                    const int pm = e >> 8, j = e & 255;
                    int t, slot; const float* base; int len;
                    if (pm < NMX_L) { const int s = pm / 33, ti = pm - s * 33; t = 254 * ti - 1 + j; len = SEQ; slot = s; base = XL + (size_t)s * SEQ * DM; }
                    else { const int q = pm - NMX_L; const int s = q >> 1, ti = q & 1; t = 254 * ti - 1 + j; len = CTXL; slot = 4; base = XCA + (size_t)s * CTXL * DM; }
                    const bool ok = (t >= 0 && t < len);
                    const float* src = ok ? (base + (size_t)t * DM) : nullptr;
                    if (pm < NMX_L || !ok) norm_mod_row(src, nw, modl + slot * 6144 + 3072, modl + slot * 6144 + 4096, XN + (size_t)e * DM, lane);
                    else {
                        const size_t ro = (size_t)(src - XCA);
                        norm_mod_row(src, nw, modl + slot * 6144 + 3072, modl + slot * 6144 + 4096, XN + (size_t)e * DM, lane, (const float*)Hb + ro, 4, XCB + ro);
                    }
                }
            } else if (k == 5) {
                const int nM = need_ctx ? NMX_ALL : NMX_L;
                pg8::Gemm g{XN, (const bf16_t*)(wl + W_UP_OFF), nM * 256, UPC, DM, DM}; pg8::StaticOrder S; S.init(nM * 256, UPC, G, bx);
                pg8::EpiUpConv E{ACT, ka->in[19] + (size_t)l * 3 * UPC, ka->in[20] + (size_t)l * UPC};
                pg8::OneUnit one;
#ifndef DIS_UP
                for (int rep = 0; rep < REP_UP; ++rep) for (int i = 0; S.next(i, one.u); ++i) pg8::gemm_phase<pg8::EpiUpConv, pg8::OneUnit, false, true>(lds, g, one, E);
#endif
            } else {
                const bool isout = (k == 3); const int KK = isout ? DM : DFF;
                const bf16_t* Ap = isout ? (const bf16_t*)Ob : (const bf16_t*)ACT; const bf16_t* Bp = (const bf16_t*)(wl + (isout ? W_OUT_OFF : W_DN_OFF));
                {
                    pg8::Gemm g{Ap, Bp, ML, DM, KK, KK}; pg8::StaticOrder S; S.init(ML, DM, G, bx);
                    pg8::EpiRes E{isout ? srcL : (const float*)XL, nullptr, XL, nullptr, modl, isout ? 2048 : 5120};
#ifndef DIS_OUT
#if REP_OD > 1
                    { pg8::EpiRes E2 = E; E2.outL = isout ? (float*)Hb : (float*)XN; pg8::gemm_phase<pg8::EpiRes, pg8::StaticOrder, true, true>(lds, g, S, E2); }
#endif
                    pg8::gemm_phase<pg8::EpiRes, pg8::StaticOrder, true, true>(lds, g, S, E);
#endif
                }
                if (need_ctx) {
                    const int P = isout ? 4 : 11, klen = KK / P;
                    for (int su = bx; su < 16 * P; su += G) {
                        const int tile = su / P, part = su - tile * P;
                        pg8::Gemm gs{Ap + (size_t)ML * KK + part * klen, Bp + part * klen, MC, DM, klen, KK};
                        pg8::OneUnit one; one.u.pm = tile >> 2; one.u.pn = tile & 3;
                        pg8::EpiSlab EA{(isout ? (float*)Hb : (float*)Ob) + (size_t)part * 1024 * 1024, modl + 4 * 6144 + (isout ? 2048 : 5120)};
                        pg8::gemm_phase<pg8::EpiSlab, pg8::OneUnit, false, true>(lds, gs, one, EA);
                    }
                }
            }
        }
        if (ph + 1 < ph_hi && kargs()->coop) {
            if (ph == 0) cg::this_grid().sync();
            else { XcdBarrier b; b.bar = (unsigned*)kargs()->ws; b.x = xb_xcc_id(); b.st = bar_st; xcd_barrier(b); }
        }
    }
}

extern "C" void kernel_launch(void* const* d_in, const int* in_sizes, int n_in, void* d_out, int out_size, void* d_ws, size_t ws_size, hipStream_t stream) {
    static int grid = 0;
    if (grid == 0) {
        if (n_in != 23 || out_size != ML * DM || ws_size < WS_END) { fprintf(stderr, "kernel_launch: unexpected shapes (n_in %d out %d ws %zu need %zu)\n", n_in, out_size, ws_size, (size_t)WS_END); grid = -1; return; }
        int dev = 0, cus = 0, per_cu = 0;
        if (hipGetDevice(&dev) != hipSuccess || hipDeviceGetAttribute(&cus, hipDeviceAttributeMultiprocessorCount, dev) != hipSuccess) { grid = -1; return; }
        if (hipFuncSetAttribute((const void*)fwd_kernel, hipFuncAttributeMaxDynamicSharedMemorySize, LDS_BYTES) != hipSuccess) { fprintf(stderr, "kernel_launch: hipFuncSetAttribute failed\n"); grid = -1; return; }
        if (hipOccupancyMaxActiveBlocksPerMultiprocessor(&per_cu, (const void*)fwd_kernel, 512, LDS_BYTES) != hipSuccess || per_cu < 1) fprintf(stderr, "kernel_launch: occupancy query says %d\n", per_cu);
        (void)hipGetLastError();
        grid = cus;
    }
    if (grid < 0) return;
    Args a{};
    for (int i = 0; i < 23; ++i) a.in[i] = (const float*)d_in[i];
    a.out = (float*)d_out; a.ws = (unsigned char*)d_ws;
#if MK_MULTI
    for (int ph = 0; ph < N_PHASES; ++ph) {
        a.ph_lo = ph; a.ph_hi = ph + 1; a.coop = 0;
        hipLaunchKernelGGL(fwd_kernel, dim3(grid), dim3(512), LDS_BYTES, stream, a);
    }
#else
    a.ph_lo = 0; a.ph_hi = N_PHASES; a.coop = 1;
    if (hipMemsetAsync(d_ws, 0, 16384, stream) != hipSuccess) { fprintf(stderr, "kernel_launch: memset failed\n"); return; }
    void* args[] = {&a};
    hipError_t e = hipLaunchCooperativeKernel((const void*)fwd_kernel, dim3(grid), dim3(512), args, LDS_BYTES, stream);
    if (e != hipSuccess) fprintf(stderr, "cooperative launch failed: %s (grid %d)\n", hipGetErrorString(e), grid);
#endif
}
```

Baseline: 7.427 ms.

## Rework attention units with triple-buffered software pipeline and fast paths with safe fallback

Diff-attention unit A becomes a triple-buffered, software-pipelined loop. QK for the next tile overlaps the PV accumulation of the current tile, and the per-tile max-reference logic is dropped in favour of an overflow flag that reruns the unit through a safe online-softmax path. Window and neighborhood units get fast variants with the same fallback scheme. Context queries are merged into the main work loops, and the four context sequences are packed into fewer up-projection tiles to cut padded rows. This adds code complexity and a recompute path that costs time when it triggers.

```diff
diff --git a/kernel.hip b/kernel.hip
--- a/kernel.hip
+++ b/kernel.hip
@@ -22,6 +22,9 @@
 #endif
 #ifndef REP_P
 #define REP_P 1
+#endif
+#ifndef REP_BC
+#define REP_BC 1
 #endif
 #ifndef REP_M
 #define REP_M 1
@@ -189,13 +192,14 @@
 #pragma unroll
             for (int e = 0; e < 4; ++e) { bg[e] = a0[e]; bg[4 + e] = a1[e]; bv[e] = b0[e]; bv[4 + e] = b1[e]; }
         }
-        int seqlen, rowbase, ti;
-        if (u.pm < 132) { const int s = u.pm / 33; ti = u.pm - s * 33; seqlen = 8192; rowbase = s * 8192; }
-        else { const int q = u.pm - 132; const int s = q >> 1; ti = q & 1; seqlen = 256; rowbase = 32768 + s * 256; }
+        const bool lat = u.pm < 132; int rowbase, ti;
+        if (lat) { const int s = u.pm / 33; ti = u.pm - s * 33; rowbase = s * 8192; } else { ti = u.pm - 132; rowbase = 32768; }
         asm volatile("s_waitcnt lgkmcnt(0)" ::: "memory"); __builtin_amdgcn_s_barrier(); asm volatile("" ::: "memory");
         for (int it = tid; it < 254 * 16; it += 512) {
-            const int j = 1 + (it >> 4); const int t = 254 * ti - 1 + j;
-            if (t < seqlen) {
+            const int j = 1 + (it >> 4); const int p = 254 * ti - 1 + j;
+            int orow; bool ok;
+            if (lat) { ok = p < 8192; orow = rowbase + p; } else { const int sq = p / 257, r = p - sq * 257; ok = (p < 1029) && (r != 0); orow = rowbase + sq * 256 + r - 1; }
+            if (ok) {
                 float g[8], v[8];
 #pragma unroll
                 for (int e = 0; e < 8; ++e) { g[e] = bg[e]; v[e] = bv[e]; }
@@ -215,7 +219,7 @@
 #pragma unroll
                 for (int e = 0; e < 8; ++e) o[e] = g[e] / (1.f + __expf(-g[e])) * v[e];
                 u32x4 w; w.x = cvt_pk_bf16(o[0], o[1]); w.y = cvt_pk_bf16(o[2], o[3]); w.z = cvt_pk_bf16(o[4], o[5]); w.w = cvt_pk_bf16(o[6], o[7]);
-                *(u32x4*)(ACT + (size_t)(rowbase + t) * 2816 + gcol) = w;
+                *(u32x4*)(ACT + (size_t)orow * 2816 + gcol) = w;
             }
         }
         asm volatile("s_waitcnt lgkmcnt(0)" ::: "memory"); __builtin_amdgcn_s_barrier(); asm volatile("" ::: "memory");
@@ -352,7 +356,7 @@
 constexpr int DM = 1024, NB = 4, SEQ = 8192, DEPTH = 4, CTXL = 256;
 constexpr int ML = NB * SEQ, MC = NB * CTXL, MT = ML + MC;
 constexpr int INC = 2816, DFF = 2816, UPC = 5632;
-constexpr int NMX_L = NB * 33, NMX_ALL = NB * 33 + NB * 2;
+constexpr int NMX_L = NB * 33, NMX_ALL = NB * 33 + 5;
 constexpr float LOG2E = 1.4426950408889634f;
 
 constexpr size_t MiB = 1u << 20;
@@ -458,6 +462,52 @@
         }
 }
 
+__device__ __forceinline__ void unit_A_safe(const bool CTXQ, LAS unsigned char* lds, const bf16_t* H, bf16_t* Ob, int b, int h, int qb, float lam, float ofac, const float* subw) {
+    const int tid = pg8_ltid(), lane = tid & 63, r32 = lane & 31, hh = lane >> 5, wid = tid >> 6;
+    const int qrow = CTXQ ? (ML + b * CTXL + wid * 32 + r32) : (b * SEQ + qb * 256 + wid * 32 + r32);
+    const int qcol = h * 64, kcol = 256 + h * 64, vcol = 512 + h * 64;
+    bf16x8 qf[4];
+#pragma unroll
+    for (int ks = 0; ks < 4; ++ks) qf[ks] = *(const bf16x8*)(H + (size_t)qrow * INC + qcol + 16 * ks + 8 * hh);
+    const int NT = CTXQ ? 4 : 132;
+    f32x16 O1[2], O2[2];
+#pragma unroll
+    for (int r = 0; r < 16; ++r) { O1[0][r] = 0.f; O1[1][r] = 0.f; O2[0][r] = 0.f; O2[1][r] = 0.f; }
+    float m1 = -INFINITY, m2 = -INFINITY, l1 = 0.f, l2 = 0.f;
+    TileRegs R;
+    tile_gload(R, H, CTXQ ? (ML + b * CTXL) : (b * SEQ), kcol, vcol, tid);
+    for (int t = 0; t < NT; ++t) {
+        __syncthreads();
+        tile_swrite(R, lds, tid);
+        __syncthreads();
+        if (t + 1 < NT) { const int tn = t + 1; const int krow = CTXQ ? (ML + b * CTXL + 64 * tn) : (tn < 128 ? b * SEQ + 64 * tn : ML + b * CTXL + 64 * (tn - 128)); tile_gload(R, H, krow, kcol, vcol, tid); }
+        { f32x16 s[2]; s[0] = qk_block<0, 2>(lds, 0, r32, hh, qf); s[1] = qk_block<0, 2>(lds, 1, r32, hh, qf); softmax_pv(s, m1, l1, O1, lds, r32, hh); }
+        __builtin_amdgcn_sched_barrier(0);
+        { f32x16 s[2]; s[0] = qk_block<2, 2>(lds, 0, r32, hh, qf); s[1] = qk_block<2, 2>(lds, 1, r32, hh, qf); softmax_pv(s, m2, l2, O2, lds, r32, hh); }
+        __builtin_amdgcn_sched_barrier(0);
+    }
+    l1 = xhalf_sum(l1); l2 = xhalf_sum(l2);
+    const float i1 = 1.f / l1, i2 = lam / l2;
+    float ss = 0.f;
+#pragma unroll
+    for (int dvb = 0; dvb < 2; ++dvb)
+#pragma unroll
+        for (int r = 0; r < 16; ++r) { const float o = O1[dvb][r] * i1 - O2[dvb][r] * i2; O1[dvb][r] = o; ss += o * o; }
+    ss = xhalf_sum(ss);
+    float li_ = ofac; asm volatile("" : "+s"(li_));
+    const float rn = rsqrtf(ss * (1.f / 64.f) + 1e-6f) * (1.f - li_);
+#pragma unroll
+    for (int dvb = 0; dvb < 2; ++dvb)
+#pragma unroll
+        for (int g = 0; g < 4; ++g) {
+            const f32x4 w = *(const f32x4*)(subw + dvb * 32 + 8 * g + 4 * hh);
+#pragma unroll
+            for (int e = 0; e < 4; ++e) O1[dvb][4 * g + e] *= rn * w[e];
+        }
+    store_o(O1, Ob + (size_t)qrow * DM + h * 64, hh);
+}
+
+
 constexpr int A_KP = 144, A_VP = 192, A_VOFF = 64 * A_KP, A_BUF = A_VOFF + 64 * A_VP;
 constexpr float ATHR = 10.f;
 typedef short v4i16_t __attribute__((ext_vector_type(4)));
@@ -490,8 +540,55 @@
     for (int r = 0; r < 16; ++r) s[r] = __builtin_amdgcn_exp2f(s[r]);
 }
 constexpr float AREF = 20.f, AGUARD = 60.f;
-template <bool CTXQ>
-__device__ __forceinline__ void unit_A(LAS unsigned char* lds, const bf16_t* H, bf16_t* Ob, int b, int h, int qb, float lam, float ofac, const float* subw) {
+#ifndef SGB_V
+#define SGB_V 5
+#endif
+template <bool HAVE>
+__device__ __forceinline__ void stepA(bf16x8 (&pc)[2][2], const LAS unsigned char* kbuf, int kb, const LAS unsigned char* vb, const LAS unsigned char* qs, int r32, int hh,
+                                      float mref1, float mref2, f32x16 (&O1)[2], f32x16 (&O2)[2], f32x16& L1, f32x16& L2, const bf16x8& ones) {
+    const LAS unsigned char* kp = kbuf + (kb * 32 + r32) * A_KP + hh * 16;
+    const bf16x8 k0 = *(const LAS bf16x8*)(kp), k1 = *(const LAS bf16x8*)(kp + 32), k2 = *(const LAS bf16x8*)(kp + 64), k3 = *(const LAS bf16x8*)(kp + 96);
+    const bf16x8 q0 = *(const LAS bf16x8*)(qs), q1 = *(const LAS bf16x8*)(qs + 32), q2 = *(const LAS bf16x8*)(qs + 64), q3 = *(const LAS bf16x8*)(qs + 96);
+    bf16x8 vf[2][2];
+#pragma unroll
+    for (int sk = 0; sk < 2; ++sk)
+#pragma unroll
+        for (int dvb = 0; dvb < 2; ++dvb) {
+            const LAS unsigned char* a = vb + 16 * sk * A_VP + dvb * 64;
+            const s16x4 lo = vtr(a), hi = vtr(a + 8 * A_VP);
+            vf[sk][dvb] = (bf16x8){lo[0], lo[1], lo[2], lo[3], hi[0], hi[1], hi[2], hi[3]};
+        }
+    const f32x16 z = {0.f, 0.f, 0.f, 0.f, 0.f, 0.f, 0.f, 0.f, 0.f, 0.f, 0.f, 0.f, 0.f, 0.f, 0.f, 0.f};
+    f32x16 s1 = __builtin_amdgcn_mfma_f32_32x32x16_bf16(k0, q0, z, 0, 0, 0);
+    f32x16 s2 = __builtin_amdgcn_mfma_f32_32x32x16_bf16(k2, q2, z, 0, 0, 0);
+    s1 = __builtin_amdgcn_mfma_f32_32x32x16_bf16(k1, q1, s1, 0, 0, 0);
+    s2 = __builtin_amdgcn_mfma_f32_32x32x16_bf16(k3, q3, s2, 0, 0, 0);
+#pragma unroll
+    for (int sk = 0; sk < 2; ++sk) {
+        L1 = __builtin_amdgcn_mfma_f32_32x32x16_bf16(ones, pc[0][sk], L1, 0, 0, 0);
+        L2 = __builtin_amdgcn_mfma_f32_32x32x16_bf16(ones, pc[1][sk], L2, 0, 0, 0);
+#pragma unroll
+        for (int dvb = 0; dvb < 2; ++dvb) {
+            O1[dvb] = __builtin_amdgcn_mfma_f32_32x32x16_bf16(vf[sk][dvb], pc[0][sk], O1[dvb], 0, 0, 0);
+            O2[dvb] = __builtin_amdgcn_mfma_f32_32x32x16_bf16(vf[sk][dvb], pc[1][sk], O2[dvb], 0, 0, 0);
+        }
+    }
+    if (HAVE) {
+#pragma unroll
+        for (int r = 0; r < 16; ++r) { s1[r] -= mref1; s2[r] -= mref2; }
+    }
+    exp16(s1); exp16(s2);
+    bf16x8 pn[2][2];
+    pn[0][0] = packp(s1, 0); pn[0][1] = packp(s1, 1); pn[1][0] = packp(s2, 0); pn[1][1] = packp(s2, 1);
+#ifndef EXP_NOSGB
+    __builtin_amdgcn_sched_group_barrier(0x008, 6, 0);
+#pragma unroll
+    for (int i = 0; i < 10; ++i) { __builtin_amdgcn_sched_group_barrier(0x002, SGB_V, 0); __builtin_amdgcn_sched_group_barrier(0x008, 1, 0); }
+    __builtin_amdgcn_sched_group_barrier(0x002, 48, 0);
+#endif
+    pc[0][0] = pn[0][0]; pc[0][1] = pn[0][1]; pc[1][0] = pn[1][0]; pc[1][1] = pn[1][1];
+}
+__device__ __forceinline__ void unit_A(const bool CTXQ, LAS unsigned char* lds, const bf16_t* H, bf16_t* Ob, int b, int h, int qb, float lam, float ofac, const float* subw) {
     const int tid = pg8_ltid(), lane = tid & 63, r32 = lane & 31, hh = lane >> 5, wid = tid >> 6;
     const int qrow = CTXQ ? (ML + b * CTXL + wid * 32 + r32) : (b * SEQ + qb * 256 + wid * 32 + r32);
     const int qcol = h * 64, kcol = 256 + h * 64, vcol = 512 + h * 64;
@@ -499,71 +596,57 @@
     f32x16 O1[2], O2[2], L1, L2;
 #pragma unroll
     for (int r = 0; r < 16; ++r) { O1[0][r] = 0.f; O1[1][r] = 0.f; O2[0][r] = 0.f; O2[1][r] = 0.f; L1[r] = 0.f; L2[r] = 0.f; }
-    float mref1 = 0.f, mref2 = 0.f; bool have = false;
     const bf16x8 ones = {0x3F80, 0x3F80, 0x3F80, 0x3F80, 0x3F80, 0x3F80, 0x3F80, 0x3F80};
     const int voff = A_VOFF + (4 * hh + ((lane & 15) >> 2)) * A_VP + (((lane >> 4) & 1) * 16 + (lane & 3) * 4) * 2;
     const int krow0 = CTXQ ? (ML + b * CTXL) : (b * SEQ);
-    LAS unsigned char* qs = lds + 2 * A_BUF + (wid * 32 + r32) * A_KP + hh * 16;
+    LAS unsigned char* qs = lds + 3 * A_BUF + (wid * 32 + r32) * A_KP + hh * 16;
+    volatile LAS unsigned* flag = (volatile LAS unsigned*)(lds + RING_BYTES + 128);
     TileRegs R;
     __syncthreads();
+    if (tid == 0) *flag = 0u;
 #pragma unroll
     for (int ks = 0; ks < 4; ++ks) *(LAS bf16x8*)(qs + ks * 32) = *(const bf16x8*)(H + (size_t)qrow * INC + qcol + 16 * ks + 8 * hh);
-    tile_gload(R, H, krow0, kcol, vcol, tid);
-    tileA_swrite(R, lds, tid);
-    tile_gload(R, H, krow0 + 64, kcol, vcol, tid);
+    tile_gload(R, H, krow0, kcol, vcol, tid);       tileA_swrite(R, lds, tid);
+    tile_gload(R, H, krow0 + 64, kcol, vcol, tid);  tileA_swrite(R, lds + A_BUF, tid);
+    tile_gload(R, H, krow0 + 128, kcol, vcol, tid);
     __syncthreads();
-    for (int t = 0; t < NT; ++t) {
-        LAS unsigned char* cur = lds + (t & 1) * A_BUF;
-        if (t + 1 < NT) tileA_swrite(R, lds + ((t + 1) & 1) * A_BUF, tid);
-        if (__builtin_expect(__any((L1[0] > 1.152921504606846976e18f) || (L2[0] > 1.152921504606846976e18f)) != 0, 0)) {
-            const float sc = 8.673617379884035e-19f;
-#pragma unroll
-            for (int r = 0; r < 16; ++r) { O1[0][r] *= sc; O1[1][r] *= sc; O2[0][r] *= sc; O2[1][r] *= sc; L1[r] *= sc; L2[r] *= sc; }
-            mref1 += AGUARD; mref2 += AGUARD; have = true;
-        }
-        f32x16 S1[2], S2[2];
-        {
-            const bf16x8 q0 = *(const LAS bf16x8*)(qs), q1 = *(const LAS bf16x8*)(qs + 32), q2 = *(const LAS bf16x8*)(qs + 64), q3 = *(const LAS bf16x8*)(qs + 96);
-            const f32x16 z = {0.f, 0.f, 0.f, 0.f, 0.f, 0.f, 0.f, 0.f, 0.f, 0.f, 0.f, 0.f, 0.f, 0.f, 0.f, 0.f};
-#pragma unroll
-            for (int kb = 0; kb < 2; ++kb) {
-                const LAS unsigned char* kp = cur + (kb * 32 + r32) * A_KP + hh * 16;
-                const bf16x8 k0 = *(const LAS bf16x8*)(kp), k1 = *(const LAS bf16x8*)(kp + 32), k2 = *(const LAS bf16x8*)(kp + 64), k3 = *(const LAS bf16x8*)(kp + 96);
-                S1[kb] = __builtin_amdgcn_mfma_f32_32x32x16_bf16(k0, q0, z, 0, 0, 0);
-                S2[kb] = __builtin_amdgcn_mfma_f32_32x32x16_bf16(k2, q2, z, 0, 0, 0);
-                S1[kb] = __builtin_amdgcn_mfma_f32_32x32x16_bf16(k1, q1, S1[kb], 0, 0, 0);
-                S2[kb] = __builtin_amdgcn_mfma_f32_32x32x16_bf16(k3, q3, S2[kb], 0, 0, 0);
-            }
-        }
-        if (t == 0) {
-            const float mx1 = xhalf_max(fmaxf(max16(S1[0]), max16(S1[1]))), mx2 = xhalf_max(fmaxf(max16(S2[0]), max16(S2[1])));
-            if (__any((fabsf(mx1) > AREF) || (fabsf(mx2) > AREF)) != 0) { mref1 = mx1; mref2 = mx2; have = true; }
-        }
-        if (__builtin_expect(have, 0)) {
-#pragma unroll
-            for (int r = 0; r < 16; ++r) { S1[0][r] -= mref1; S1[1][r] -= mref1; S2[0][r] -= mref2; S2[1][r] -= mref2; }
-        }
-        if (t + 2 < NT) { const int tn = t + 2; const int krow = CTXQ ? (krow0 + 64 * tn) : (tn < 128 ? b * SEQ + 64 * tn : ML + b * CTXL + 64 * (tn - 128)); tile_gload(R, H, krow, kcol, vcol, tid); }
-#pragma unroll
-        for (int kb = 0; kb < 2; ++kb) {
-            exp16(S1[kb]); exp16(S2[kb]);
-#pragma unroll
-            for (int sk = 0; sk < 2; ++sk) {
-                const bf16x8 p1 = packp(S1[kb], sk), p2 = packp(S2[kb], sk);
-                L1 = __builtin_amdgcn_mfma_f32_32x32x16_bf16(ones, p1, L1, 0, 0, 0);
-                L2 = __builtin_amdgcn_mfma_f32_32x32x16_bf16(ones, p2, L2, 0, 0, 0);
-#pragma unroll
-                for (int dvb = 0; dvb < 2; ++dvb) {
-                    const LAS unsigned char* a = cur + voff + (kb * 32 + 16 * sk) * A_VP + dvb * 64;
-                    const s16x4 lo = vtr(a), hi = vtr(a + 8 * A_VP);
-                    const bf16x8 vf = {lo[0], lo[1], lo[2], lo[3], hi[0], hi[1], hi[2], hi[3]};
-                    O1[dvb] = __builtin_amdgcn_mfma_f32_32x32x16_bf16(vf, p1, O1[dvb], 0, 0, 0);
-                    O2[dvb] = __builtin_amdgcn_mfma_f32_32x32x16_bf16(vf, p2, O2[dvb], 0, 0, 0);
-                }
-            }
-        }
-        __syncthreads();
-    }
+    bf16x8 pc[2][2];
+    {
+        const LAS unsigned char* kp = lds + r32 * A_KP + hh * 16;
+        const f32x16 z = {0.f, 0.f, 0.f, 0.f, 0.f, 0.f, 0.f, 0.f, 0.f, 0.f, 0.f, 0.f, 0.f, 0.f, 0.f, 0.f};
+        f32x16 sa1 = __builtin_amdgcn_mfma_f32_32x32x16_bf16(*(const LAS bf16x8*)(kp), *(const LAS bf16x8*)(qs), z, 0, 0, 0);
+        sa1 = __builtin_amdgcn_mfma_f32_32x32x16_bf16(*(const LAS bf16x8*)(kp + 32), *(const LAS bf16x8*)(qs + 32), sa1, 0, 0, 0);
+        f32x16 sa2 = __builtin_amdgcn_mfma_f32_32x32x16_bf16(*(const LAS bf16x8*)(kp + 64), *(const LAS bf16x8*)(qs + 64), z, 0, 0, 0);
+        sa2 = __builtin_amdgcn_mfma_f32_32x32x16_bf16(*(const LAS bf16x8*)(kp + 96), *(const LAS bf16x8*)(qs + 96), sa2, 0, 0, 0);
+        const float mx1 = xhalf_max(max16(sa1)), mx2 = xhalf_max(max16(sa2));
+        if (__any((fabsf(mx1) > AREF) || (fabsf(mx2) > AREF)) != 0) *flag = 1u;
+        exp16(sa1); exp16(sa2);
+        pc[0][0] = packp(sa1, 0); pc[0][1] = packp(sa1, 1); pc[1][0] = packp(sa2, 0); pc[1][1] = packp(sa2, 1);
+    }
+    int bc = 0, t = 0;
+#define UNITA_STAGE() \
+        const int bn = (bc == 2 * A_BUF) ? 0 : bc + A_BUF, bw = (bn == 2 * A_BUF) ? 0 : bn + A_BUF; \
+        if (t + 2 < NT) { \
+            tileA_swrite(R, lds + bw, tid); \
+            if (t + 3 < NT) { const int tn = t + 3; const int krow = CTXQ ? (krow0 + 64 * tn) : (tn < 128 ? b * SEQ + 64 * tn : ML + b * CTXL + 64 * (tn - 128)); tile_gload(R, H, krow, kcol, vcol, tid); } \
+        }
+#define UNITA_GUARD() (__any((L1[0] > 1.152921504606846976e18f) || (L2[0] > 1.152921504606846976e18f)) != 0)
+    unsigned fl = 0u;
+    {
+        for (; t < NT; ++t) {
+            if (__builtin_expect(fl != 0u, 0)) break;
+            fl = *flag;
+            if (__builtin_expect(UNITA_GUARD(), 0)) *flag = 1u;
+            UNITA_STAGE()
+            stepA<false>(pc, lds + bc, 1, lds + bc + voff, qs, r32, hh, 0.f, 0.f, O1, O2, L1, L2, ones);
+            stepA<false>(pc, lds + bn, 0, lds + bc + voff + 32 * A_VP, qs, r32, hh, 0.f, 0.f, O1, O2, L1, L2, ones);
+            __syncthreads();
+            bc = bn;
+        }
+    }
+#undef UNITA_STAGE
+#undef UNITA_GUARD
+    if (*flag != 0u) { unit_A_safe(CTXQ, lds, H, Ob, b, h, qb, lam, ofac, subw); return; }
     const float i1 = 1.f / L1[0], i2 = lam / L2[0];
     float ss = 0.f;
 #pragma unroll
@@ -571,7 +654,8 @@
 #pragma unroll
         for (int r = 0; r < 16; ++r) { const float o = O1[dvb][r] * i1 - O2[dvb][r] * i2; O1[dvb][r] = o; ss += o * o; }
     ss = xhalf_sum(ss);
-    const float rn = rsqrtf(ss * (1.f / 64.f) + 1e-6f) * ofac;
+    float li_ = ofac; asm volatile("" : "+s"(li_));
+    const float rn = rsqrtf(ss * (1.f / 64.f) + 1e-6f) * (1.f - li_);
 #pragma unroll
     for (int dvb = 0; dvb < 2; ++dvb)
 #pragma unroll
@@ -588,8 +672,12 @@
     if (MODE == 2) return (t < 4) ? (ML + b * CTXL + 64 * t) : (b * SEQ + 64 * (lo + t - 4));
     return ML + b * CTXL + 64 * t;
 }
-template <int MODE>
-__device__ __forceinline__ void unit_BC(LAS unsigned char* lds, const bf16_t* H, bf16_t* Ob, int b, int hd, int blk, const float* sink_l, const float* rpb_l) {
+__device__ __forceinline__ int tile_row_r(int MODE, int t, int b, int lo, int nloc) {
+    if (MODE == 1) return (t < nloc) ? (b * SEQ + 64 * (lo + t)) : (ML + b * CTXL + 64 * (t - nloc));
+    if (MODE == 2) return (t < 4) ? (ML + b * CTXL + 64 * t) : (b * SEQ + 64 * (lo + t - 4));
+    return ML + b * CTXL + 64 * t;
+}
+__device__ __forceinline__ void unit_BC(const int MODE, LAS unsigned char* lds, const bf16_t* H, bf16_t* Ob, int b, int hd, int blk, const float* sink_l, const float* rpb_l) {
     const int tid = pg8_ltid(), lane = tid & 63, r32 = lane & 31, hh = lane >> 5, wid = tid >> 6;
     int qrow, qcol, kcol, vcol, ocol, qpos = 0, r_w = 0, qc = 0, lo = 0, nloc = 0;
     float m = -INFINITY, l = 0.f;
@@ -622,13 +710,13 @@
     if (MODE == 2) { rs = r_w - 4; if (rs < 0) rs = 0; if (rs > 120) rs = 120; }
     const LAS float* rpbs = (const LAS float*)(lds + L_RPB);
     TileRegs R;
-    tile_gload(R, H, tile_row_f<MODE>(0, b, lo, nloc), kcol, vcol, tid);
+    tile_gload(R, H, tile_row_r(MODE, 0, b, lo, nloc), kcol, vcol, tid);
     for (int t = 0; t < NT; ++t) {
         __syncthreads();
         tile_swrite(R, lds, tid);
         if (MODE == 2 && t == 0) { for (int i = tid; i < 465; i += 512) ((LAS float*)(lds + L_RPB))[i] = rpb_l[hd * 465 + i] * LOG2E; }
         __syncthreads();
-        if (t + 1 < NT) tile_gload(R, H, tile_row_f<MODE>(t + 1, b, lo, nloc), kcol, vcol, tid);
+        if (t + 1 < NT) tile_gload(R, H, tile_row_r(MODE, t + 1, b, lo, nloc), kcol, vcol, tid);
         bool active = true; int kr = 0;
         if (MODE == 2 && t >= 4) { kr = lo + t - 4; active = (kr >= rs) && (kr < rs + 8); }
         if (active) {
@@ -662,6 +750,129 @@
 #pragma unroll
     for (int r = 0; r < 16; ++r) { O[0][r] *= il; O[1][r] *= il; }
     store_o(O, Ob + (size_t)qrow * DM + ocol, hh);
+}
+
+template <int MODE>
+__device__ __forceinline__ void bcf_compute(const LAS unsigned char* cur, int t, int nloc, int lo, int qpos, int kr, int r_w, int qc, const bf16x8 (&qf)[4], f32x16 (&O)[2], f32x16& L,
+                                            const bf16x8& ones, const LAS float* rpbs, int voff, int r32, int hh) {
+    f32x16 s[2];
+    const f32x16 z = {0.f, 0.f, 0.f, 0.f, 0.f, 0.f, 0.f, 0.f, 0.f, 0.f, 0.f, 0.f, 0.f, 0.f, 0.f, 0.f};
+#pragma unroll
+    for (int kb = 0; kb < 2; ++kb) {
+        const LAS unsigned char* kp = cur + (kb * 32 + r32) * A_KP + hh * 16;
+        s[kb] = __builtin_amdgcn_mfma_f32_32x32x16_bf16(*(const LAS bf16x8*)(kp), qf[0], z, 0, 0, 0);
+        s[kb] = __builtin_amdgcn_mfma_f32_32x32x16_bf16(*(const LAS bf16x8*)(kp + 32), qf[1], s[kb], 0, 0, 0);
+        s[kb] = __builtin_amdgcn_mfma_f32_32x32x16_bf16(*(const LAS bf16x8*)(kp + 64), qf[2], s[kb], 0, 0, 0);
+        s[kb] = __builtin_amdgcn_mfma_f32_32x32x16_bf16(*(const LAS bf16x8*)(kp + 96), qf[3], s[kb], 0, 0, 0);
+    }
+    if (MODE == 1 && t < nloc) {
+        const int kbase = 64 * (lo + t) - qpos;
+#pragma unroll
+        for (int kb = 0; kb < 2; ++kb)
+#pragma unroll
+            for (int r = 0; r < 16; ++r) { const int d = kbase + kb * 32 + crow(r, hh); if (d > 128 || d < -128) s[kb][r] = -INFINITY; }
+    }
+    if (MODE == 2 && t >= 4) {
+        int cs = qc - 8; if (cs < 0) cs = 0; if (cs > 48) cs = 48;
+        const int bbase = (kr - r_w + 7) * 31 + 15 - qc;
+#pragma unroll
+        for (int kb = 0; kb < 2; ++kb)
+#pragma unroll
+            for (int r = 0; r < 16; ++r) {
+                const int kc = kb * 32 + crow(r, hh);
+                const bool ok = (kc >= cs) && (kc < cs + 16);
+                int bi = bbase + kc; bi = ok ? bi : 0;
+                const float bias = rpbs[bi];
+                s[kb][r] = ok ? (s[kb][r] + bias) : -INFINITY;
+            }
+    }
+#pragma unroll
+    for (int kb = 0; kb < 2; ++kb) {
+        exp16(s[kb]);
+#pragma unroll
+        for (int sk = 0; sk < 2; ++sk) {
+            const bf16x8 p = packp(s[kb], sk);
+            L = __builtin_amdgcn_mfma_f32_32x32x16_bf16(ones, p, L, 0, 0, 0);
+#pragma unroll
+            for (int dvb = 0; dvb < 2; ++dvb) {
+                const LAS unsigned char* a = cur + voff + (kb * 32 + 16 * sk) * A_VP + dvb * 64;
+                const s16x4 vlo = vtr(a), vhi = vtr(a + 8 * A_VP);
+                const bf16x8 vf = {vlo[0], vlo[1], vlo[2], vlo[3], vhi[0], vhi[1], vhi[2], vhi[3]};
+                O[dvb] = __builtin_amdgcn_mfma_f32_32x32x16_bf16(vf, p, O[dvb], 0, 0, 0);
+            }
+        }
+    }
+}
+template <int MODE>
+__device__ __forceinline__ bool unit_BC_fast(LAS unsigned char* lds, const bf16_t* H, bf16_t* Ob, int b, int hd, int blk, const float* sink_l, const float* rpb_l) {
+    const int tid = pg8_ltid(), lane = tid & 63, r32 = lane & 31, hh = lane >> 5, wid = tid >> 6;
+    int qrow, qcol, kcol, vcol, ocol, qpos = 0, r_w = 0, qc = 0, lo = 0, nloc = 0;
+    float linit = 0.f;
+    if (MODE == 1) {
+        const int g = wid >> 2, head = hd * 2 + g; qpos = 128 * blk + 32 * (wid & 3) + r32; qrow = b * SEQ + qpos;
+        qcol = 768 + head * 64; kcol = 1024 + hd * 64; vcol = 1152 + hd * 64; ocol = 256 + head * 64;
+        lo = 2 * blk - 2; if (lo < 0) lo = 0; int hi = 2 * blk + 3; if (hi > 127) hi = 127; nloc = hi - lo + 1;
+        linit = __builtin_amdgcn_exp2f(sink_l[head] * LOG2E);
+    } else if (MODE == 3) {
+        const int head = hd * 2 + blk; qrow = ML + b * CTXL + wid * 32 + r32;
+        qcol = 768 + head * 64; kcol = 1024 + hd * 64; vcol = 1152 + hd * 64; ocol = 256 + head * 64;
+        linit = __builtin_amdgcn_exp2f(sink_l[head] * LOG2E);
+    } else if (MODE == 2) {
+        r_w = 4 * blk + (wid >> 1); qc = 32 * (wid & 1) + r32; qrow = b * SEQ + r_w * 64 + qc;
+        qcol = 1280 + hd * 64; kcol = 1536 + hd * 64; vcol = 1792 + hd * 64; ocol = 512 + hd * 64;
+        int a0 = 4 * blk - 4; if (a0 < 0) a0 = 0; if (a0 > 120) a0 = 120; int a3 = 4 * blk + 3 - 4; if (a3 < 0) a3 = 0; if (a3 > 120) a3 = 120;
+        lo = a0; nloc = a3 + 7 - a0 + 1;
+    } else {
+        qrow = ML + b * CTXL + wid * 32 + r32;
+        qcol = 1280 + hd * 64; kcol = 1536 + hd * 64; vcol = 1792 + hd * 64; ocol = 512 + hd * 64;
+    }
+    bf16x8 qf[4];
+#pragma unroll
+    for (int ks = 0; ks < 4; ++ks) qf[ks] = *(const bf16x8*)(H + (size_t)qrow * INC + qcol + 16 * ks + 8 * hh);
+    f32x16 O[2], L;
+#pragma unroll
+    for (int r = 0; r < 16; ++r) { O[0][r] = 0.f; O[1][r] = 0.f; L[r] = linit; }
+    const bf16x8 ones = {0x3F80, 0x3F80, 0x3F80, 0x3F80, 0x3F80, 0x3F80, 0x3F80, 0x3F80};
+    const int NT = 4 + nloc;
+    int rs = 0;
+    if (MODE == 2) { rs = r_w - 4; if (rs < 0) rs = 0; if (rs > 120) rs = 120; }
+    const int voff = A_VOFF + (4 * hh + ((lane & 15) >> 2)) * A_VP + (((lane >> 4) & 1) * 16 + (lane & 3) * 4) * 2;
+    LAS float* rpbs = (LAS float*)(lds + 2 * A_BUF);
+    volatile LAS unsigned* flag = (volatile LAS unsigned*)(lds + RING_BYTES + 128);
+    TileRegs Ra, Rb;
+    __syncthreads();
+    if (tid == 0) *flag = 0u;
+    if (MODE == 2) { for (int i = tid; i < 465; i += 512) rpbs[i] = rpb_l[hd * 465 + i] * LOG2E; }
+    tile_gload(Ra, H, tile_row_f<MODE>(0, b, lo, nloc), kcol, vcol, tid);
+    tileA_swrite(Ra, lds, tid);
+    tile_gload(Rb, H, tile_row_f<MODE>(1, b, lo, nloc), kcol, vcol, tid);
+    tile_gload(Ra, H, tile_row_f<MODE>(2, b, lo, nloc), kcol, vcol, tid);
+    __syncthreads();
+#define BCF_TILE(T, RS) { \
+        const int t = (T); \
+        const LAS unsigned char* cur = lds + (t & 1) * A_BUF; \
+        if (t + 1 < NT) { \
+            tileA_swrite(RS, lds + ((t + 1) & 1) * A_BUF, tid); \
+            if (t + 3 < NT) tile_gload(RS, H, tile_row_f<MODE>(t + 3, b, lo, nloc), kcol, vcol, tid); \
+        } \
+        bool active = true; int kr = 0; \
+        if (MODE == 2 && t >= 4) { kr = lo + t - 4; active = (kr >= rs) && (kr < rs + 8); } \
+        if (active) bcf_compute<MODE>(cur, t, nloc, lo, qpos, kr, r_w, qc, qf, O, L, ones, rpbs, voff, r32, hh); \
+        __syncthreads(); }
+    for (int t2 = 0; t2 < NT; t2 += 2) {
+        BCF_TILE(t2, Rb)
+        if (t2 + 1 < NT) BCF_TILE(t2 + 1, Ra)
+    }
+#undef BCF_TILE
+    const float lsum = L[0];
+    if (__any(!((lsum > 1e-30f) && (lsum < 1e30f))) != 0) *flag = 1u;
+    __syncthreads();
+    if (*flag != 0u) return true;
+    const float il = 1.f / lsum;
+#pragma unroll
+    for (int r = 0; r < 16; ++r) { O[0][r] *= il; O[1][r] *= il; }
+    store_o(O, Ob + (size_t)qrow * DM + ocol, hh);
+    return false;
 }
 }
 __device__ __forceinline__ float silu_f(float v) { return v / (1.f + __expf(-v)); }
@@ -826,7 +1037,7 @@
         bf16_t* XN = (bf16_t*)(ws + WS_XN); bf16_t* Ob = (bf16_t*)(ws + WS_O); bf16_t* Hb = (bf16_t*)(ws + WS_H); bf16_t* ACT = Hb;
         float* XL = ka->out;
         if (ph == 0) {
-          for (int rep = 0; rep < REP_P; ++rep) {
+          {
             const float* w_mod = ka->in[6]; const float* c_in = ka->in[1]; const float* cctx_in = ka->in[3];
             for (int it = gw; it < 1536; it += NGW) {
                 const int ks = it & 15, cgp = (it >> 4) % 24, l = it / 384;
@@ -892,7 +1103,7 @@
             const float* srcL = (l == 0) ? ka->in[0] : XL;
             if (k == 0) {
                 const float* nw = ka->in[4] + l * 1024;
-                for (int rep = 0; rep < REP_M; ++rep) for (int m = gw; m < MT; m += NGW) {
+                for (int m = gw; m < MT; m += NGW) {
                     const bool lat = m < ML; const int slot = lat ? (m >> 13) : 4;
                     if (lat) norm_mod_row(srcL + (size_t)m * DM, nw, modl + slot * 6144, modl + slot * 6144 + 1024, XN + (size_t)m * DM, lane);
                     else {
@@ -905,7 +1116,7 @@
                 pg8::Gemm g{XN, (const bf16_t*)wl, MT, INC, DM, DM}; pg8::StaticOrder S; S.init(MT, INC, G, bx);
                 pg8::EpiInProj E{Hb, tabA, tabB};
 #ifndef DIS_IN
-                for (int rep = 0; rep < REP_IN; ++rep) pg8::gemm_phase<pg8::EpiInProj, pg8::StaticOrder, true, true>(lds, g, S, E);
+                pg8::gemm_phase<pg8::EpiInProj, pg8::StaticOrder, true, true>(lds, g, S, E);
 #endif
             } else if (k == 2) {
                 float lam, ofac;
@@ -913,32 +1124,29 @@
                     float d1 = 0.f, d2 = 0.f;
                     for (int i = 0; i < 32; ++i) { d1 += ka->in[10][l * 32 + i] * ka->in[11][l * 32 + i]; d2 += ka->in[12][l * 32 + i] * ka->in[13][l * 32 + i]; }
                     const float li = 0.8f - 0.6f * expf(-0.3f * (float)l);
-                    lam = expf(d1) - expf(d2) + li; ofac = 1.f - li;
+                    lam = expf(d1) - expf(d2) + li;
+                    lam = __uint_as_float(__builtin_amdgcn_readfirstlane(__float_as_uint(lam))); ofac = __uint_as_float(__builtin_amdgcn_readfirstlane(__float_as_uint(li)));
                 }
                 const float* subw = ka->in[14] + l * 64; const float* sink_l = ka->in[15] + l * 4; const float* rpb_l = ka->in[16] + (size_t)l * 4 * 465;
 #ifndef DIS_A
-                for (int rep = 0; rep < REP_A; ++rep) for (int u = vcu; u < 512; u += G) att::unit_A<false>(lds, Hb, Ob, u >> 7, (u >> 5) & 3, u & 31, lam, ofac, subw);
+                for (int u = vcu; u < 512 + (need_ctx ? 16 : 0); u += G) {
+                    const bool cq = u >= 512; const int bh = cq ? (u - 512) : (u >> 5);
+                    att::unit_A(cq, lds, Hb, Ob, bh >> 2, bh & 3, u & 31, lam, ofac, subw);
+                }
 #endif
 #ifndef DIS_B
-                for (int rep = 0; rep < REP_M; ++rep) for (int u = vcu; u < 512; u += G) att::unit_BC<1>(lds, Hb, Ob, u >> 7, (u >> 6) & 1, u & 63, sink_l, rpb_l);
-#endif
-#ifndef DIS_C
-                for (int rep = 0; rep < REP_M; ++rep) for (int u = vcu; u < 512; u += G) att::unit_BC<2>(lds, Hb, Ob, u >> 7, (u >> 5) & 3, u & 31, sink_l, rpb_l);
-#endif
-#ifndef DIS_CTX
-                if (need_ctx) {
-                    for (int rep = 0; rep < REP_M; ++rep) for (int u = vcu; u < 48; u += G) {
-                        const int kind = u >> 4, bh = u & 15;
-                        if (kind == 0) att::unit_A<true>(lds, Hb, Ob, bh >> 2, bh & 3, 0, lam, ofac, subw);
-                        else if (kind == 1) att::unit_BC<3>(lds, Hb, Ob, bh >> 2, (bh >> 1) & 1, bh & 1, sink_l, rpb_l);
-                        else att::unit_BC<4>(lds, Hb, Ob, bh >> 2, bh & 3, 0, sink_l, rpb_l);
-                    }
+                for (int u = vcu; u < 1024 + (need_ctx ? 32 : 0); u += G) {
+                    int mode, ub, uh, ublk; bool redo = true;
+                    if (u < 512) { mode = 1; ub = u >> 7; uh = (u >> 6) & 1; ublk = u & 63; redo = att::unit_BC_fast<1>(lds, Hb, Ob, ub, uh, ublk, sink_l, rpb_l); }
+                    else if (u < 1024) { const int v = u - 512; mode = 2; ub = v >> 7; uh = (v >> 5) & 3; ublk = v & 31; redo = att::unit_BC_fast<2>(lds, Hb, Ob, ub, uh, ublk, sink_l, rpb_l); }
+                    else { const int v = u - 1024, bh = v & 15; if (v < 16) { mode = 3; ub = bh >> 2; uh = (bh >> 1) & 1; ublk = bh & 1; } else { mode = 4; ub = bh >> 2; uh = bh & 3; ublk = 0; } }
+                    if (redo) att::unit_BC(mode, lds, Hb, Ob, ub, uh, ublk, sink_l, rpb_l);
                 }
 #endif
                 {
                     const float* cwl = ka->in[17] + (size_t)l * 3 * 256;
                     const int rows = need_ctx ? MT : ML;
-                    for (int rep = 0; rep < REP_M; ++rep) for (int idx = vcu * 512 + tid; idx < rows * 32; idx += G * 512) {
+                    for (int idx = vcu * 512 + tid; idx < rows * 32; idx += G * 512) {
                         const int row = idx >> 5, c0 = (idx & 31) * 8;
                         int t, len; if (row < ML) { t = row & 8191; len = SEQ; } else { t = (row - ML) & 255; len = CTXL; }
                         const bf16_t* hp = Hb + (size_t)row * INC + 2048 + c0;
@@ -963,11 +1171,11 @@
             } else if (k == 4) {
                 const float* nw = ka->in[5] + l * 1024;
                 const int nrows = (need_ctx ? NMX_ALL : NMX_L) * 256;
-                for (int rep = 0; rep < REP_M; ++rep) for (int e = gw; e < nrows; e += NGW) {
+                for (int e = gw; e < nrows; e += NGW) {
                     const int pm = e >> 8, j = e & 255;
                     int t, slot; const float* base; int len;
                     if (pm < NMX_L) { const int s = pm / 33, ti = pm - s * 33; t = 254 * ti - 1 + j; len = SEQ; slot = s; base = XL + (size_t)s * SEQ * DM; }
-                    else { const int q = pm - NMX_L; const int s = q >> 1, ti = q & 1; t = 254 * ti - 1 + j; len = CTXL; slot = 4; base = XCA + (size_t)s * CTXL * DM; }
+                    else { const int p = 254 * (pm - NMX_L) - 1 + j; const int sq = (p < 0) ? 0 : p / 257, r = p - sq * 257; t = (p >= 0 && p < 1029 && r != 0) ? (r - 1) : -1; len = CTXL; slot = 4; base = XCA + (size_t)sq * CTXL * DM; }
                     const bool ok = (t >= 0 && t < len);
                     const float* src = ok ? (base + (size_t)t * DM) : nullptr;
                     if (pm < NMX_L || !ok) norm_mod_row(src, nw, modl + slot * 6144 + 3072, modl + slot * 6144 + 4096, XN + (size_t)e * DM, lane);
@@ -982,7 +1190,7 @@
                 pg8::EpiUpConv E{ACT, ka->in[19] + (size_t)l * 3 * UPC, ka->in[20] + (size_t)l * UPC};
                 pg8::OneUnit one;
 #ifndef DIS_UP
-                for (int rep = 0; rep < REP_UP; ++rep) for (int i = 0; S.next(i, one.u); ++i) pg8::gemm_phase<pg8::EpiUpConv, pg8::OneUnit, false, true>(lds, g, one, E);
+                for (int i = 0; S.next(i, one.u); ++i) pg8::gemm_phase<pg8::EpiUpConv, pg8::OneUnit, false, true>(lds, g, one, E);
 #endif
             } else {
                 const bool isout = (k == 3); const int KK = isout ? DM : DFF;
@@ -991,9 +1199,6 @@
                     pg8::Gemm g{Ap, Bp, ML, DM, KK, KK}; pg8::StaticOrder S; S.init(ML, DM, G, bx);
                     pg8::EpiRes E{isout ? srcL : (const float*)XL, nullptr, XL, nullptr, modl, isout ? 2048 : 5120};
 #ifndef DIS_OUT
-#if REP_OD > 1
-                    { pg8::EpiRes E2 = E; E2.outL = isout ? (float*)Hb : (float*)XN; pg8::gemm_phase<pg8::EpiRes, pg8::StaticOrder, true, true>(lds, g, S, E2); }
-#endif
                     pg8::gemm_phase<pg8::EpiRes, pg8::StaticOrder, true, true>(lds, g, S, E);
 #endif
                 }
```

Result: no change. 7.353 ms (-1.0%).
